# Optimization experiments

Measured on AMD Instinct MI355X. Metric: run time of the kernel, lower is better.

The kernel has to match this reference:

```python
"""One inference step of a single-layer hybrid decoder (parallel pooling + retention branches merged by
sigmoid gates, then a ConvFFN-style gated MLP), with Gemma-2 sandwich RMSNorm around both sub-layers.

Inputs:
  x_prompt   (BATCH, SEQ, D_MODEL)            new sequences, positions 0..SEQ-1
  x_sample   (DEC_BATCH, DEC_SEQ, D_MODEL)    new tokens at positions PAST_LEN..PAST_LEN+DEC_SEQ-1
  state_pool (DEC_BATCH, POOL_MAX-1, D_POOL)  last 15 pooling-branch input rows
  state_ret  (DEC_BATCH, N_HEADS, DK, DV)     retention recurrent state
  state_conv (DEC_BATCH, CONV_K-1, 2*D_FF)    last 2 up-projected FFN rows
  weights    (see setup_inputs)
Outputs (tuple):
  y_prompt        (BATCH, SEQ, D_MODEL)
  y_sample        (DEC_BATCH, DEC_SEQ, D_MODEL)
  new_pool_prompt (BATCH, POOL_MAX-1, D_POOL)
  new_ret_prompt  (BATCH, N_HEADS, DK, DV)
  new_conv_prompt (BATCH, CONV_K-1, 2*D_FF)
  new_pool_sample (DEC_BATCH, POOL_MAX-1, D_POOL)
  new_ret_sample  (DEC_BATCH, N_HEADS, DK, DV)
  new_conv_sample (DEC_BATCH, CONV_K-1, 2*D_FF)
"""
import jax, jax.numpy as jnp
from jax import lax

D_MODEL = 2048
BATCH = 4
SEQ = 2048
DEPTH = 1
DEC_BATCH = 128
DEC_SEQ = 8
PAST_LEN = 16384

POOL_WINDOWS = (2, 4, 8, 16)
POOL_MAX = 16
D_POOL = D_MODEL // 2
POOL_GROUP = D_POOL // 4
POOL_OUT_GROUP = D_MODEL // 4
N_HEADS = 8
DK = 128
DV = 256
D_QK = N_HEADS * DK
D_V = N_HEADS * DV
RET_CHUNK = 128
ROPE_BASE = 10000.0
D_FF = 5632
CONV_K = 3
EPS = 1e-6

IN_SPLITS = (D_POOL, D_QK, D_QK, D_V, D_V, D_MODEL, D_MODEL)
N_IN = sum(IN_SPLITS)


def _split_points(sizes):
    pts, acc = [], 0
    for s in sizes[:-1]:
        acc += s
        pts.append(acc)
    return pts


def rmsnorm(x, g):
    x32 = x.astype(jnp.float32)
    y = x32 * lax.rsqrt(jnp.mean(x32 * x32, axis=-1, keepdims=True) + EPS)
    return (y * g.astype(jnp.float32)).astype(x.dtype)


def rotary(x, pos):
    half = DK // 2
    theta = ROPE_BASE ** (-jnp.arange(half, dtype=jnp.float32) / half)
    ang = pos.astype(jnp.float32)[:, None] * theta[None, :]
    cos = jnp.cos(ang)[None, :, None, :]
    sin = jnp.sin(ang)[None, :, None, :]
    x32 = x.astype(jnp.float32)
    x1, x2 = x32[..., :half], x32[..., half:]
    return jnp.concatenate([x1 * cos - x2 * sin, x2 * cos + x1 * sin], axis=-1)


def pool_mix(u_ext, pos, w_pool, pool_scale):
    """u_ext: (B, POOL_MAX-1+L, D_POOL) with POOL_MAX-1 preceding rows; trailing-window mean minus token."""
    P = POOL_MAX
    L = u_ext.shape[1] - (P - 1)
    u32 = u_ext.astype(jnp.float32)
    cz = jnp.concatenate([jnp.zeros_like(u32[:, :1]), jnp.cumsum(u32, axis=1)], axis=1)
    u = u32[:, P - 1:]
    outs = []
    for g, w in enumerate(POOL_WINDOWS):
        sl = slice(g * POOL_GROUP, (g + 1) * POOL_GROUP)
        wsum = cz[:, P:P + L, sl] - cz[:, P - w:P - w + L, sl]
        cnt = jnp.minimum(w, pos + 1).astype(jnp.float32)[None, :, None]
        z = wsum / cnt - u[:, :, sl]
        outs.append(jnp.einsum('bld,de->ble', z, w_pool[g].astype(jnp.float32)))
    a = jnp.concatenate(outs, axis=-1) * pool_scale.astype(jnp.float32)
    return a.astype(u_ext.dtype)


def retention(q, k, v, state0):
    """Chunkwise-recurrent retention, exact per-token causal: o_n = sum_{m<=n} gamma^(n-m) (q_n.k_m) v_m.
    q,k: (B,L,H,DK) f32, v: (B,L,H,DV) f32, state0: (B,H,DK,DV)."""
    B, L = q.shape[0], q.shape[1]
    C = RET_CHUNK if L % RET_CHUNK == 0 else L
    n = L // C
    log_g = jnp.log(1.0 - 2.0 ** (-5.0 - jnp.arange(N_HEADS, dtype=jnp.float32)))
    idx = jnp.arange(C, dtype=jnp.float32)
    rel = idx[:, None] - idx[None, :]
    dmask = jnp.where(rel >= 0, jnp.exp(jnp.maximum(rel, 0.0)[None] * log_g[:, None, None]), 0.0)
    xi = jnp.exp((idx + 1.0)[None, :] * log_g[:, None])
    zeta = jnp.exp((C - 1.0 - idx)[None, :] * log_g[:, None])
    g_c = jnp.exp(C * log_g)

    def to_chunks(t):
        d = t.shape[-1]
        return t.reshape(B, n, C, N_HEADS, d).transpose(1, 0, 3, 2, 4)

    def step(R, inp):
        qc, kc, vc = inp
        s = jnp.einsum('bhid,bhjd->bhij', qc, kc) * dmask[None]
        o = jnp.einsum('bhij,bhjv->bhiv', s, vc) + \
            jnp.einsum('bhid,bhdv->bhiv', qc, R) * xi[None, :, :, None]
        R = R * g_c[None, :, None, None] + \
            jnp.einsum('bhjd,bhjv->bhdv', kc * zeta[None, :, :, None], vc)
        return R, o

    R, o = lax.scan(step, state0.astype(jnp.float32), (to_chunks(q), to_chunks(k), to_chunks(v)))
    o = o.transpose(1, 0, 3, 2, 4).reshape(B, L, N_HEADS, DV)
    return o, R


def causal_dwconv(u_ext, conv_w, conv_b):
    L = u_ext.shape[1] - (CONV_K - 1)
    y = conv_b[None, None, :]
    for j in range(CONV_K):
        y = y + u_ext[:, j:j + L] * conv_w[j][None, None, :]
    return y


def layer(x, pos, pool_buf, ret_state, conv_buf,
          g_pre_mix, w_in, w_pool, pool_scale, gn_gain, w_out, g_post_mix,
          g_pre_ffn, w_up, conv_w, conv_b, w_down, g_post_ffn):
    B, L, _ = x.shape
    h = rmsnorm(x, g_pre_mix)
    proj = jnp.einsum('bld,dn->bln', h, w_in)
    u_pool, q, k, v, g_ret, g_a, g_r = jnp.split(proj, _split_points(IN_SPLITS), axis=-1)

    pool_ext = jnp.concatenate([pool_buf.astype(u_pool.dtype), u_pool], axis=1)
    a = pool_mix(pool_ext, pos, w_pool, pool_scale)

    q = rotary(q.reshape(B, L, N_HEADS, DK), pos)
    k = rotary(k.reshape(B, L, N_HEADS, DK), pos) * (DK ** -0.5)
    v = v.reshape(B, L, N_HEADS, DV).astype(jnp.float32)
    o, R = retention(q, k, v, ret_state)
    mu = jnp.mean(o, axis=-1, keepdims=True)
    var = jnp.mean(jnp.square(o - mu), axis=-1, keepdims=True)
    o = ((o - mu) * lax.rsqrt(var + EPS)).reshape(B, L, D_V) * gn_gain.astype(jnp.float32)
    r = (jax.nn.silu(g_ret.astype(jnp.float32)) * o).astype(x.dtype)

    m = jax.nn.sigmoid(g_a) * a + jax.nn.sigmoid(g_r) * r
    x1 = x + rmsnorm(jnp.einsum('bld,de->ble', m, w_out), g_post_mix)

    h2 = rmsnorm(x1, g_pre_ffn)
    up = jnp.einsum('bld,df->blf', h2, w_up)
    up_ext = jnp.concatenate([conv_buf.astype(up.dtype), up], axis=1)
    c = causal_dwconv(up_ext, conv_w, conv_b)
    val, gate = c[..., :D_FF], c[..., D_FF:]
    f = jnp.einsum('blf,fd->bld', jax.nn.gelu(gate, approximate=True) * val, w_down)
    y = x1 + rmsnorm(f, g_post_ffn)

    new_pool = pool_ext[:, -(POOL_MAX - 1):]
    new_conv = up_ext[:, -(CONV_K - 1):]
    return y, new_pool, R.astype(x.dtype), new_conv


def setup_inputs(seed: int = 0) -> dict:
    key = jax.random.key(seed)
    ks = jax.random.split(key, 20)
    f32 = jnp.float32
    nrm = lambda k, s: jax.random.normal(k, s, f32)
    return {
        "x_prompt": nrm(ks[0], (BATCH, SEQ, D_MODEL)),
        "x_sample": nrm(ks[1], (DEC_BATCH, DEC_SEQ, D_MODEL)),
        "state_pool": nrm(ks[2], (DEC_BATCH, POOL_MAX - 1, D_POOL)),
        "state_ret": 0.1 * nrm(ks[3], (DEC_BATCH, N_HEADS, DK, DV)),
        "state_conv": nrm(ks[4], (DEC_BATCH, CONV_K - 1, 2 * D_FF)),
        "g_pre_mix": 1.0 + 0.02 * nrm(ks[5], (D_MODEL,)),
        "w_in": nrm(ks[6], (D_MODEL, N_IN)) * D_MODEL ** -0.5,
        "w_pool": nrm(ks[7], (4, POOL_GROUP, POOL_OUT_GROUP)) * POOL_GROUP ** -0.5,
        "pool_scale": 1.0 + 0.1 * nrm(ks[8], (D_MODEL,)),
        "gn_gain": 1.0 + 0.02 * nrm(ks[9], (D_V,)),
        "w_out": nrm(ks[10], (D_MODEL, D_MODEL)) * D_MODEL ** -0.5,
        "g_post_mix": 1.0 + 0.02 * nrm(ks[11], (D_MODEL,)),
        "g_pre_ffn": 1.0 + 0.02 * nrm(ks[12], (D_MODEL,)),
        "w_up": nrm(ks[13], (D_MODEL, 2 * D_FF)) * D_MODEL ** -0.5,
        "conv_w": nrm(ks[14], (CONV_K, 2 * D_FF)) * CONV_K ** -0.5,
        "conv_b": 0.01 * nrm(ks[15], (2 * D_FF,)),
        "w_down": nrm(ks[16], (D_FF, D_MODEL)) * D_FF ** -0.5,
        "g_post_ffn": 1.0 + 0.02 * nrm(ks[17], (D_MODEL,)),
    }


def reference(x_prompt, x_sample, state_pool, state_ret, state_conv,
              g_pre_mix, w_in, w_pool, pool_scale, gn_gain, w_out, g_post_mix,
              g_pre_ffn, w_up, conv_w, conv_b, w_down, g_post_ffn):
    weights = (g_pre_mix, w_in, w_pool, pool_scale, gn_gain, w_out, g_post_mix,
               g_pre_ffn, w_up, conv_w, conv_b, w_down, g_post_ffn)
    Bp, Lp = x_prompt.shape[0], x_prompt.shape[1]
    Ls = x_sample.shape[1]
    pos_p = jnp.arange(Lp, dtype=jnp.int32)
    pos_s = PAST_LEN + jnp.arange(Ls, dtype=jnp.int32)

    yp, sp_pool, sp_ret, sp_conv = x_prompt, None, None, None
    ys, ss_pool, ss_ret, ss_conv = x_sample, None, None, None
    for _ in range(DEPTH):
        yp, sp_pool, sp_ret, sp_conv = layer(
            yp, pos_p,
            jnp.zeros((Bp, POOL_MAX - 1, D_POOL), x_prompt.dtype),
            jnp.zeros((Bp, N_HEADS, DK, DV), x_prompt.dtype),
            jnp.zeros((Bp, CONV_K - 1, 2 * D_FF), x_prompt.dtype),
            *weights)
        ys, ss_pool, ss_ret, ss_conv = layer(
            ys, pos_s, state_pool, state_ret, state_conv, *weights)
    return (yp, ys, sp_pool, sp_ret, sp_conv, ss_pool, ss_ret, ss_conv)
```

## Files before the change

### kernel.hip

```cpp
#include <hip/hip_runtime.h>
#include <cstdio>
#include <cstdint>
namespace pg8 {
#define PG8_LAS __attribute__((address_space(3)))
typedef unsigned short bf16_t;
typedef short bf16x8 __attribute__((ext_vector_type(8)));
typedef float f32x4 __attribute__((ext_vector_type(4)));
typedef unsigned u32x4 __attribute__((ext_vector_type(4)));
constexpr int BM = 256, BK = 64, HALF = 128, HTB = HALF * BK * 2  , STAGE_BYTES = 8 * HTB, NXCD = 8, WGM = 2;

__host__ __device__ __forceinline__ int lds_byte(int r, int c) { const int st = (r >> 4) * 2 + (c >> 5), rr = r & 15, cc = c & 31, ob = rr * 64 + cc * 2; return st * 1024 + (ob ^ (((ob >> 9) & 1) << 5)); }
__host__ __device__ __forceinline__ void stage_rc(int b, int& R, int& C) { const int st = b / 1024, sb = b % 1024, swz = sb ^ (((sb >> 9) & 1) << 5); R = (st >> 1) * 16 + swz / 64; C = (st & 1) * 32 + (swz % 64) / 2; }
__host__ __device__ __forceinline__ int perm32(int rho) { const int n = rho >> 4, i = rho & 15; return 8 * (i >> 2) + 4 * n + (i & 3); }

struct Unit { int pm, pn, k0, nt, np, piece, slot; };
struct Gemm { const bf16_t* A; const bf16_t* Bt; int M, N, K; };

struct StaticOrder {
    int nM, nN, nwg, G, c;
    __host__ __device__ void init(int M, int N, int G_, int c_) { nM = M / BM; nN = N / BM; nwg = nM * nN; G = G_; c = c_; }
    __host__ __device__ bool next(int i, Unit& u) const {
        const long L = (long)i * G + c; if (L >= nwg) return false;
        int wgid = (int)L;
#ifndef ORDER_NOREMAP
        { const int q = nwg / NXCD, r = nwg % NXCD, xcd = wgid % NXCD, off = wgid / NXCD; wgid = (xcd < r ? xcd * (q + 1) : r * (q + 1) + (xcd - r) * q) + off; }
#endif
        const int nig = WGM * nN, gid = wgid / nig, fm = gid * WGM, gsz = (nM - fm) < WGM ? (nM - fm) : WGM;
        u.pm = fm + ((wgid % nig) % gsz); u.pn = (wgid % nig) / gsz; return true;
    }
    __device__ __forceinline__ void a_ready(const Unit&) const {}
    __device__ __forceinline__ void done(const Unit&) const {}
};


struct HybridOrder {
    int nM, nN, nwg, G, c, ntk, nfull, nrem, np;
    __host__ __device__ void init(int M, int N, int K, int G_, int c_, bool allow_split = true) {
        nM = M / BM; nN = N / BM; nwg = nM * nN; G = G_; c = c_; ntk = K / BK; nfull = nwg / G; nrem = nwg - nfull * G; np = 0;
        if (allow_split && nrem > 0 && (G % NXCD) == 0) { const int grp = (nrem + NXCD - 1) / NXCD; int p = (G / NXCD) / grp; const int maxp = ntk / 4; if (p > maxp) p = maxp; if (p > 8) p = 8; if (p >= 2) np = p; }
    }
    __host__ __device__ void map(long L, Unit& u) const {
        int wgid = (int)L;
#ifndef ORDER_NOREMAP
        { const int q = nwg / NXCD, r = nwg % NXCD, xcd = wgid % NXCD, off = wgid / NXCD; wgid = (xcd < r ? xcd * (q + 1) : r * (q + 1) + (xcd - r) * q) + off; }
#endif
        const int nig = WGM * nN, gid = wgid / nig, fm = gid * WGM, gsz = (nM - fm) < WGM ? (nM - fm) : WGM;
        u.pm = fm + ((wgid % nig) % gsz); u.pn = (wgid % nig) / gsz; u.k0 = 0; u.nt = ntk; u.np = 0; u.piece = 0; u.slot = 0;
    }
    __host__ __device__ bool next(int i, Unit& u) const {
        if (i < nfull) { map((long)i * G + c, u); return true; }
        if (i > nfull || nrem == 0) return false;
        if (np == 0) { if (c >= nrem) return false; map((long)nfull * G + c, u); return true; }
        const int x = c % NXCD, j = c / NXCD, grp = j / np, p = j - grp * np, r = grp * NXCD + x;
        if (r >= nrem) return false;
        map((long)nfull * G + r, u);
        const int pairs = ntk / 2, base = pairs / np, extra = pairs - base * np, first_big = np - extra;
        const int start = p * base + (p > first_big ? p - first_big : 0), len = base + (p >= first_big ? 1 : 0);
        u.k0 = 2 * start; u.nt = 2 * len; u.np = np; u.piece = p; u.slot = r; return true;
    }
    __device__ __forceinline__ void a_ready(const Unit&) const {}
    __device__ __forceinline__ void done(const Unit&) const {}
};
struct SplitCtx { float* slabs; unsigned* cnt; };

__device__ __forceinline__ unsigned cvt_pk_bf16(float lo, float hi) { unsigned r; asm volatile("v_cvt_pk_bf16_f32 %0, %1, %2" : "=v"(r) : "v"(lo), "v"(hi)); return r; }
typedef float f32x2 __attribute__((ext_vector_type(2)));
__device__ __forceinline__ f32x2 gelu_pk(f32x2 v) {
    const f32x2 av = __builtin_elementwise_abs(v), d = av * 0.2316418882f + 1.0f;
    f32x2 t; t.x = __builtin_amdgcn_rcpf(d.x); t.y = __builtin_amdgcn_rcpf(d.y);
    f32x2 q = t * 0.5307027145f + (-0.7265760135f); q = q * t + 0.7107068705f; q = q * t + (-0.142248368f); q = q * t + 0.127414796f; q = q * t;
    const f32x2 s = (v * v) * (-0.72134752044f);
    f32x2 e; e.x = __builtin_amdgcn_exp2f(s.x); e.y = __builtin_amdgcn_exp2f(s.y);
    const f32x2 m = v * (q * e), r = v - m;
    f32x2 o; o.x = v.x < 0.f ? m.x : r.x; o.y = v.y < 0.f ? m.y : r.y; return o;
}

template <int ACT> struct EpiBf16 {
    static constexpr bool PERM = true, AFTER_DRAIN = false;
    bf16_t* O; int ldc;
    __device__ __forceinline__ void tri(const f32x4 v0, const f32x4 v1, const Unit& u, int ai, int bj, int m, int wr, int wc, int fr, int fq) const {
        bf16_t* p = O + (size_t)(u.pm * BM + ai * HALF + wr * 64 + m * 16 + fr) * ldc + u.pn * BM + bj * HALF + wc * 32 + 8 * fq;
        u32x4 w; w.x = cvt_pk_bf16(v0[0], v0[1]); w.y = cvt_pk_bf16(v0[2], v0[3]); w.z = cvt_pk_bf16(v1[0], v1[1]); w.w = cvt_pk_bf16(v1[2], v1[3]);
        *(u32x4*)p = w;
    }
    __device__ __forceinline__ void operator()(const f32x4 (&acc)[2][2][4][2], const Unit& u, int wr, int wc, int fr, int fq) const {
#pragma unroll
        for (int ai = 0; ai < 2; ++ai)
#pragma unroll
            for (int m = 0; m < 4; ++m)
#pragma unroll
                for (int bj = 0; bj < 2; ++bj) tri(acc[ai][bj][m][0], acc[ai][bj][m][1], u, ai, bj, m, wr, wc, fr, fq);
    }
};
struct EpiF32 {
    static constexpr bool PERM = false, AFTER_DRAIN = false;
    float* C; int ldc;
    __device__ __forceinline__ void tri(const f32x4 v0, const f32x4 v1, const Unit& u, int ai, int bj, int m, int wr, int wc, int fr, int fq) const {
        float* p = C + (size_t)(u.pm * BM + ai * HALF + wr * 64 + m * 16 + fr) * ldc + u.pn * BM + bj * HALF + wc * 32 + 4 * fq;
        *(f32x4*)p = v0; *(f32x4*)(p + 16) = v1;
    }
    __device__ __forceinline__ void operator()(const f32x4 (&acc)[2][2][4][2], const Unit& u, int wr, int wc, int fr, int fq) const {
#pragma unroll
        for (int ai = 0; ai < 2; ++ai)
#pragma unroll
            for (int m = 0; m < 4; ++m)
#pragma unroll
                for (int bj = 0; bj < 2; ++bj) tri(acc[ai][bj][m][0], acc[ai][bj][m][1], u, ai, bj, m, wr, wc, fr, fq);
    }
};
typedef unsigned u32x2 __attribute__((ext_vector_type(2)));
__device__ __forceinline__ f32x4 bf4_to_f32(u32x2 x) { f32x4 o; o[0] = __builtin_bit_cast(float, x.x << 16); o[1] = __builtin_bit_cast(float, x.x & 0xffff0000u); o[2] = __builtin_bit_cast(float, x.y << 16); o[3] = __builtin_bit_cast(float, x.y & 0xffff0000u); return o; }
template <int NP, class Epi> __device__ __forceinline__ void split_epilogue(const f32x4 (&acc)[2][2][4][2], const Unit& u, const Epi& E, const SplitCtx& X, int tid, int wr, int wc, int fr, int fq) {
    constexpr int SLAB = 32 * 512 * 8;
    const __amdgpu_buffer_rsrc_t rs = __builtin_amdgcn_make_buffer_rsrc((void*)((char*)X.slabs + (size_t)(u.slot * u.np) * SLAB), 0, u.np * SLAB, 0x00020000);
    {
        const int so = u.piece * SLAB;
#pragma unroll
        for (int r = 0; r < 32; ++r) { const f32x4 v = acc[r >> 4][(r >> 3) & 1][(r >> 1) & 3][r & 1]; u32x2 w; w.x = cvt_pk_bf16(v[0], v[1]); w.y = cvt_pk_bf16(v[2], v[3]);
            __builtin_amdgcn_raw_buffer_store_b64(w, rs, (unsigned)(tid * 8), so + r * 4096, 16); }
    }
    asm volatile("s_waitcnt vmcnt(0)" ::: "memory");
    asm volatile("" ::: "memory"); __builtin_amdgcn_s_barrier(); asm volatile("" ::: "memory");
    if (tid == 0) {
        unsigned* cw = X.cnt + 64 * u.slot;
        (void)__hip_atomic_fetch_add(cw, 1u, __ATOMIC_RELAXED, __HIP_MEMORY_SCOPE_AGENT);
        unsigned sp = 0;
        while (__hip_atomic_load(cw, __ATOMIC_RELAXED, __HIP_MEMORY_SCOPE_AGENT) < (unsigned)u.np) { __builtin_amdgcn_s_sleep(1); if (++sp > (1u << 24)) break; }
        __builtin_amdgcn_fence(__ATOMIC_ACQUIRE, "agent");
        asm volatile("s_waitcnt vmcnt(0)" ::: "memory");
    }
    asm volatile("" ::: "memory"); __builtin_amdgcn_s_barrier(); asm volatile("" ::: "memory");
    const int q0 = (16 * u.piece) / u.np, q1 = (16 * (u.piece + 1)) / u.np;
#pragma unroll 1
    for (int q = q0; q < q1; ++q) {
        const unsigned vo = (unsigned)(tid * 8 + q * 8192);
        f32x4 v0 = (f32x4){0.f, 0.f, 0.f, 0.f}, v1 = v0;
        if (u.np == NP) {
            u32x2 t0[NP], t1[NP];
#pragma unroll
            for (int pp = 0; pp < NP; ++pp) { t0[pp] = __builtin_amdgcn_raw_buffer_load_b64(rs, vo, pp * SLAB, 0); t1[pp] = __builtin_amdgcn_raw_buffer_load_b64(rs, vo, pp * SLAB + 4096, 0); }
#pragma unroll
            for (int pp = 0; pp < NP; ++pp) { v0 += bf4_to_f32(t0[pp]); v1 += bf4_to_f32(t1[pp]); }
        } else {
            for (int pp = 0; pp < u.np; ++pp) { v0 += bf4_to_f32(__builtin_amdgcn_raw_buffer_load_b64(rs, vo, pp * SLAB, 0)); v1 += bf4_to_f32(__builtin_amdgcn_raw_buffer_load_b64(rs, vo, pp * SLAB + 4096, 0)); }
        }
        E.tri(v0, v1, u, q >> 3, (q >> 2) & 1, q & 3, wr, wc, fr, fq);
    }
}
template <class Epi, class Sched, bool ALIGN_EPI = false, bool SP2 = false, int NP = 8>
__device__ __forceinline__ void gemm_phase(PG8_LAS unsigned char* lds, const Gemm g, const Sched& S, const Epi& E, const SplitCtx& X) {
    int tid_ = threadIdx.x; asm volatile("" : "+v"(tid_));
    const int tid = tid_, wid = __builtin_amdgcn_readfirstlane(tid >> 6), lane = tid & 63, wr = wid >> 2, wc = wid & 3, fr = lane & 15, fq = lane >> 4;
    const int K = g.K;
    unsigned voffA[2], voffB[2];
#pragma unroll
    for (int i = 0; i < 2; ++i) { int R, C; stage_rc(tid * 16 + i * 8192, R, C); const int Rb = Epi::PERM ? ((R & ~31) + perm32(R & 31)) : R;
        voffA[i] = (unsigned)(R * K + C) * 2u; voffB[i] = (unsigned)(Rb * K + C) * 2u; }
    const size_t kstep = (size_t)(BK * 2);
    const size_t hstep = (size_t)HALF * K * 2;
    const size_t tstep = 2 * hstep;
    const unsigned ldsw = (unsigned)wid * 1024u;
    const int aoff = lds_byte(wr * 64 + fr, fq * 8), boff = lds_byte(wc * 32 + fr, fq * 8);
#define PG8_SA(b, h) (((b) * 2 + (h)) * HTB)
#define PG8_SB(b, h) ((4 + (b) * 2 + (h)) * HTB)
#define PG8_STAGE(bufoff, gbase, voff) do { _Pragma("unroll") for (int _i = 0; _i < 2; ++_i) \
        __builtin_amdgcn_global_load_lds((const unsigned*)((const char*)(gbase) + (voff)[_i]), (PG8_LAS unsigned*)(lds + (bufoff) + ldsw + _i * 8192), 16, 0, 0); } while (0)
#define PG8_LDA(dst, b, h) do { _Pragma("unroll") for (int m = 0; m < 4; ++m) _Pragma("unroll") for (int k = 0; k < 2; ++k) dst[m][k] = *(const PG8_LAS bf16x8*)(lds + PG8_SA(b, h) + aoff + m * 2048 + k * 1024); } while (0)
#define PG8_LDB(dst, b, h) do { _Pragma("unroll") for (int n = 0; n < 2; ++n) _Pragma("unroll") for (int k = 0; k < 2; ++k) dst[n][k] = *(const PG8_LAS bf16x8*)(lds + PG8_SB(b, h) + boff + n * 2048 + k * 1024); } while (0)
#define PG8_MMA(ai, bj, At, Bt) do { __builtin_amdgcn_s_setprio(1); _Pragma("unroll") for (int m = 0; m < 4; ++m) _Pragma("unroll") for (int n = 0; n < 2; ++n) _Pragma("unroll") for (int k = 0; k < 2; ++k) \
        acc[ai][bj][m][n] = __builtin_amdgcn_mfma_f32_16x16x32_bf16(Bt[n][k], At[m][k], acc[ai][bj][m][n], 0, 0, 0); __builtin_amdgcn_s_setprio(0); } while (0)
#define PG8_WAIT_V(n) asm volatile("s_waitcnt vmcnt(" #n ")" ::: "memory")
#define PG8_WAIT_L(n) asm volatile("s_waitcnt lgkmcnt(" #n ")" ::: "memory")
#define PG8_BAR __builtin_amdgcn_s_barrier()
#define PG8_SCHED __builtin_amdgcn_sched_barrier(0)
    Unit cur, nxt; int ui = 0;
    if (!S.next(0, cur)) return;
    f32x4 acc[2][2][4][2];
#pragma unroll
    for (int a = 0; a < 2; ++a)
#pragma unroll
        for (int b = 0; b < 2; ++b)
#pragma unroll
            for (int m = 0; m < 4; ++m)
#pragma unroll
                for (int n = 0; n < 2; ++n) acc[a][b][m][n] = (f32x4){0.f, 0.f, 0.f, 0.f};
    bf16x8 At[4][2], B0[2][2], B1[2][2];
    const char* cA = (const char*)g.A + (size_t)cur.pm * tstep + (size_t)cur.k0 * kstep; const char* cB = (const char*)g.Bt + (size_t)cur.pn * tstep + (size_t)cur.k0 * kstep;
    S.a_ready(cur);
    if constexpr (SP2) {
        PG8_STAGE(PG8_SB(0, 0), cB, voffB); PG8_STAGE(PG8_SB(0, 1), cB + hstep, voffB); PG8_STAGE(PG8_SA(0, 0), cA, voffA); PG8_STAGE(PG8_SA(0, 1), cA + hstep, voffA);
        if (wr == 1) PG8_BAR;
        PG8_WAIT_V(2); PG8_BAR;
        PG8_STAGE(PG8_SB(1, 0), cB + kstep, voffB); PG8_STAGE(PG8_SA(1, 0), cA + kstep, voffA); PG8_STAGE(PG8_SB(1, 1), cB + hstep + kstep, voffB);
        PG8_WAIT_V(6); PG8_BAR;
    } else {
        PG8_STAGE(PG8_SB(0, 0), cB, voffB); PG8_STAGE(PG8_SA(0, 0), cA, voffA); PG8_STAGE(PG8_SB(0, 1), cB + hstep, voffB); PG8_STAGE(PG8_SA(0, 1), cA + hstep, voffA);
        if (wr == 1) PG8_BAR;
        PG8_WAIT_V(4); PG8_BAR;
        PG8_STAGE(PG8_SB(1, 0), cB + kstep, voffB); PG8_STAGE(PG8_SA(1, 0), cA + kstep, voffA); PG8_STAGE(PG8_SB(1, 1), cB + hstep + kstep, voffB);
        PG8_WAIT_V(6); PG8_BAR;
    }
    for (;;) {
        const bool has_next = S.next(ui + 1, nxt);
        const char* nA = has_next ? (const char*)g.A + (size_t)nxt.pm * tstep + (size_t)nxt.k0 * kstep : cA; const char* nB = has_next ? (const char*)g.Bt + (size_t)nxt.pn * tstep + (size_t)nxt.k0 * kstep : cB;
        const int nt = cur.nt;
        for (int t = 0; t < nt; t += 2) {
            const bool last = (t == nt - 2);
            const char* a1 = cA + (size_t)(t + 1) * kstep;
            const char* a2 = last ? nA : cA + (size_t)(t + 2) * kstep; const char* b2 = last ? nB : cB + (size_t)(t + 2) * kstep;
            const char* a3 = a2 + kstep; const char* b3 = b2 + kstep;
            if (last && has_next) S.a_ready(nxt);
            if constexpr (SP2) {
            PG8_LDB(B0, 0, 0); PG8_LDB(B1, 0, 1); PG8_SCHED; PG8_LDA(At, 0, 0); PG8_STAGE(PG8_SA(1, 1), a1 + hstep, voffA);
            PG8_WAIT_V(8); PG8_WAIT_L(0); PG8_BAR; PG8_MMA(0, 0, At, B0); PG8_MMA(0, 1, At, B1); PG8_BAR; PG8_SCHED;
            PG8_LDA(At, 0, 1); PG8_STAGE(PG8_SB(0, 0), b2, voffB); PG8_STAGE(PG8_SB(0, 1), b2 + hstep, voffB); PG8_STAGE(PG8_SA(0, 0), a2, voffA);
            PG8_WAIT_V(8); PG8_WAIT_L(0); PG8_BAR; PG8_MMA(1, 0, At, B0); PG8_MMA(1, 1, At, B1); PG8_BAR; PG8_SCHED;
            PG8_LDB(B0, 1, 0); PG8_LDB(B1, 1, 1); PG8_SCHED; PG8_LDA(At, 1, 0); PG8_STAGE(PG8_SA(0, 1), a2 + hstep, voffA);
            PG8_WAIT_V(8); PG8_WAIT_L(0); PG8_BAR; PG8_MMA(0, 0, At, B0); PG8_MMA(0, 1, At, B1); PG8_BAR; PG8_SCHED;
            PG8_LDA(At, 1, 1); PG8_STAGE(PG8_SB(1, 0), b3, voffB); PG8_STAGE(PG8_SB(1, 1), b3 + hstep, voffB); PG8_STAGE(PG8_SA(1, 0), a3, voffA);
            PG8_WAIT_V(8); PG8_WAIT_L(0); PG8_BAR; PG8_MMA(1, 0, At, B0); PG8_MMA(1, 1, At, B1); PG8_BAR; PG8_SCHED;
            } else {
            PG8_LDB(B0, 0, 0); PG8_SCHED; PG8_LDA(At, 0, 0); PG8_STAGE(PG8_SA(1, 1), a1 + hstep, voffA);
            PG8_WAIT_L(8); PG8_BAR; PG8_WAIT_L(0); PG8_MMA(0, 0, At, B0); PG8_BAR; PG8_SCHED;
            PG8_LDB(B1, 0, 1); PG8_STAGE(PG8_SB(0, 0), b2, voffB);
            PG8_BAR; PG8_WAIT_L(0); PG8_MMA(0, 1, At, B1); PG8_BAR;
            PG8_LDA(At, 0, 1); PG8_STAGE(PG8_SA(0, 0), a2, voffA);
            PG8_BAR; PG8_WAIT_L(0); PG8_MMA(1, 0, At, B0); PG8_BAR; PG8_SCHED;
            PG8_STAGE(PG8_SB(0, 1), b2 + hstep, voffB);
            PG8_WAIT_V(6); PG8_BAR; PG8_MMA(1, 1, At, B1); PG8_BAR;
            PG8_LDB(B0, 1, 0); PG8_SCHED; PG8_LDA(At, 1, 0); PG8_STAGE(PG8_SA(0, 1), a2 + hstep, voffA);
            PG8_WAIT_L(8); PG8_BAR; PG8_WAIT_L(0); PG8_MMA(0, 0, At, B0); PG8_BAR; PG8_SCHED;
            PG8_LDB(B1, 1, 1); PG8_STAGE(PG8_SB(1, 0), b3, voffB);
            PG8_BAR; PG8_WAIT_L(0); PG8_MMA(0, 1, At, B1); PG8_BAR;
            PG8_LDA(At, 1, 1); PG8_STAGE(PG8_SA(1, 0), a3, voffA);
            PG8_BAR; PG8_WAIT_L(0); PG8_MMA(1, 0, At, B0); PG8_BAR; PG8_SCHED;
            PG8_STAGE(PG8_SB(1, 1), b3 + hstep, voffB);
            PG8_WAIT_V(6); PG8_BAR; PG8_MMA(1, 1, At, B1); PG8_BAR;
            }
        }
        if constexpr (ALIGN_EPI) { if (wr == 0) PG8_BAR; }
        if constexpr (!Epi::AFTER_DRAIN) { if (cur.np > 0) split_epilogue<NP>(acc, cur, E, X, tid, wr, wc, fr, fq); else E(acc, cur, wr, wc, fr, fq); S.done(cur); }
        if (!has_next) break;
#pragma unroll
        for (int a = 0; a < 2; ++a)
#pragma unroll
            for (int b = 0; b < 2; ++b)
#pragma unroll
                for (int m = 0; m < 4; ++m)
#pragma unroll
                    for (int n = 0; n < 2; ++n) acc[a][b][m][n] = (f32x4){0.f, 0.f, 0.f, 0.f};
        cur = nxt; cA = nA; cB = nB; ++ui;
        if constexpr (ALIGN_EPI) { if (wr == 1) PG8_BAR; }
    }
    PG8_WAIT_V(0);
    if constexpr (!ALIGN_EPI) { if (wr == 0) PG8_BAR; }
    PG8_BAR;
    if constexpr (Epi::AFTER_DRAIN) { E.fused(acc, cur, wr, wc, fr, fq, lds, wid, lane); S.done(cur); }
#undef PG8_SA
#undef PG8_SB
#undef PG8_STAGE
#undef PG8_LDA
#undef PG8_LDB
#undef PG8_MMA
#undef PG8_WAIT_V
#undef PG8_WAIT_L
#undef PG8_BAR
#undef PG8_SCHED
}
}

#ifndef PG8_SP2
#define PG8_SP2 true
#endif
#ifndef PG8_ALIGN
#define PG8_ALIGN true
#endif
#ifndef DUP_PHASE
#define DUP_PHASE -1
#endif
#ifndef MK_N_LAUNCHES
#define MK_N_LAUNCHES 1
#endif
constexpr int NWAVES = 8;
constexpr int N_PHASES = 10;
constexpr int N_LAUNCHES = MK_N_LAUNCHES;

constexpr int MP = 8192, MS = 1024, M = MP + MS;
constexpr int D = 2048, NIN = 11264, FF = 5632, FF2 = 11264;
constexpr int NH = 8, DK = 128, DVH = 256;
constexpr int C_POOL = 0, C_Q = 1024, C_K = 2048, C_V = 3072, C_GRET = 5120, C_GA = 7168, C_GR = 9216;
constexpr float EPS = 1e-6f;
constexpr int NS = 4, DVS = DVH / NS;
constexpr size_t O_Y = 0, O_POOLP = 18874368, O_RETP = 18935808, O_CONVP = 19984384, O_POOLS = 20074496, O_RETS = 22040576, O_CONVS = 55595008, O_END = 58478592;

constexpr size_t MiB = 1u << 20;
constexpr size_t WS_CTL = 0, CTL_ZERO_BYTES = 128 * 1024;
constexpr size_t WS_WIN = 1 * MiB, WS_WUP = 45 * MiB, WS_WDN = 89 * MiB, WS_WOUT = 111 * MiB, WS_WPOOL = 119 * MiB;
constexpr size_t WS_ROPE = 120 * MiB;
constexpr size_t WS_XN = 122 * MiB;
constexpr size_t WS_PROJ = 158 * MiB;
constexpr size_t WS_O = 356 * MiB, WS_AP = 392 * MiB, WS_MM = 428 * MiB;
constexpr size_t WS_SP16 = 464 * MiB;
constexpr size_t WS_X1 = 468 * MiB;
constexpr size_t WS_END = 504 * MiB;
constexpr int CW_TMO = 0, CW_CODE = 1, CW_Q2 = 64, CW_QW = 2048, CW_BAR = 4096, CW_SPLIT = 8192;
static_assert((CW_SPLIT + 4 * 4096) * 4 <= (int)CTL_ZERO_BYTES && CW_BAR + 3456 <= CW_SPLIT, "control words inside the per-call memset");
constexpr size_t WS_SLAB_A = 356 * MiB, WS_SLAB_B = 230 * MiB;

constexpr int LDS_BYTES = 147456, LDSCTL_OFF = 143360;

#define GAS __attribute__((address_space(1)))
#define LAS __attribute__((address_space(3)))
typedef unsigned short bf16;
typedef unsigned v4u __attribute__((ext_vector_type(4)));
typedef unsigned v2u __attribute__((ext_vector_type(2)));
typedef float f32x4 __attribute__((ext_vector_type(4)));
typedef short bf16x8 __attribute__((ext_vector_type(8)));
#define RLX_AGENT __ATOMIC_RELAXED, __HIP_MEMORY_SCOPE_AGENT
#define LDS_WAIT() asm volatile("s_waitcnt lgkmcnt(0)" ::: "memory")
#define VM_WAIT() asm volatile("s_waitcnt vmcnt(0)" ::: "memory")
__device__ __forceinline__ unsigned pk2(float lo, float hi) { return pg8::cvt_pk_bf16(lo, hi); }
__device__ __forceinline__ float bflo(unsigned u) { return __uint_as_float(u << 16); }
__device__ __forceinline__ float bfhi(unsigned u) { return __uint_as_float(u & 0xffff0000u); }
__device__ __forceinline__ void unpack8(v4u x, float (&f)[8]) { f[0] = bflo(x.x); f[1] = bfhi(x.x); f[2] = bflo(x.y); f[3] = bfhi(x.y); f[4] = bflo(x.z); f[5] = bfhi(x.z); f[6] = bflo(x.w); f[7] = bfhi(x.w); }
__device__ __forceinline__ v4u pack8(const float (&f)[8]) { v4u o; o.x = pk2(f[0], f[1]); o.y = pk2(f[2], f[3]); o.z = pk2(f[4], f[5]); o.w = pk2(f[6], f[7]); return o; }
__device__ __forceinline__ v2u pack4(f32x4 a) { v2u o; o.x = pk2(a[0], a[1]); o.y = pk2(a[2], a[3]); return o; }
__device__ __forceinline__ float sigmoidf_(float x) { return __builtin_amdgcn_rcpf(1.0f + __expf(-x)); }
__device__ __forceinline__ float wave_sum(float v) {
#pragma unroll
    for (int o = 1; o < 64; o <<= 1) v += __shfl_xor(v, o);
    return v;
}
__device__ __forceinline__ bf16x8 as_bf16x8(v4u x) { return __builtin_bit_cast(bf16x8, x); }
#define MFMA16(a, b, c) __builtin_amdgcn_mfma_f32_16x16x32_bf16((a), (b), (c), 0, 0, 0)

#define XB_TMO      128
#define XB_XCNT(j)  (256  + 64 * (j))
#define XB_XSUB(j)  (1280 + 64 * (j))
#define XB_XGEN(j)  (2304 + 64 * (j))
#define XB_TOP      3328
#define XB_TOPGEN   3392
#define XCD_BAR_WORDS 3456
#define XB_SPIN_CAP (1u << 22)
__device__ __forceinline__ unsigned xb_ld(unsigned* p)              { return __hip_atomic_load(p, __ATOMIC_RELAXED, __HIP_MEMORY_SCOPE_AGENT); }
__device__ __forceinline__ unsigned xb_add(unsigned* p, unsigned v) { return __hip_atomic_fetch_add(p, v, __ATOMIC_RELAXED, __HIP_MEMORY_SCOPE_AGENT); }
__device__ __forceinline__ unsigned xb_xcc_id() { return (unsigned)__builtin_amdgcn_s_getreg((3 << 11) | 20) & 0xFu; }
#define XB_SPIN(cond, bar) do { unsigned _sp = 0; while (cond) { __builtin_amdgcn_s_sleep(1); \
    if ((++_sp & 255u) == 0u) { if (xb_ld(&(bar)[XB_TMO])) break; if (_sp > XB_SPIN_CAP) { atomicAdd(&(bar)[XB_TMO], 1u); break; } } } } while (0)
struct XcdBarrier { unsigned* bar; unsigned x; volatile LAS unsigned* st; };
__device__ __forceinline__ XcdBarrier xcd_barrier_post(unsigned* bar, volatile LAS unsigned* st) {
    XcdBarrier b; b.bar = bar; b.x = xb_xcc_id(); b.st = st;
    if (threadIdx.x == 0) (void)xb_add(&bar[XB_XCNT(b.x)], 1u);
    return b;
}
__device__ __forceinline__ void xcd_barrier_complete(unsigned* bar, unsigned x, unsigned& nloc, unsigned& nx) {
    const unsigned G = gridDim.x * gridDim.y * gridDim.z;
    unsigned sum, cnt, mine, sp = 0u;
    for (;;) {
        sum = 0u; cnt = 0u; mine = 0u;
#pragma unroll
        for (unsigned j = 0; j < 16; ++j) { const unsigned c = xb_ld(&bar[XB_XCNT(j)]); sum += c; cnt += (c > 0u) ? 1u : 0u; mine = (j == x) ? c : mine; }
        if (sum == G) break;
        __builtin_amdgcn_s_sleep(1);
        if ((++sp & 255u) == 0u) { if (xb_ld(&bar[XB_TMO])) break; if (sp > XB_SPIN_CAP) { atomicAdd(&bar[XB_TMO], 1u); break; } }
    }
    nloc = mine > 0u ? mine : 1u; nx = cnt > 0u ? cnt : 1u;
}
__device__ __forceinline__ void xcd_barrier(const XcdBarrier& b) {
    asm volatile("s_waitcnt vmcnt(0)" ::: "memory");
    __syncthreads();
    if (threadIdx.x == 0) {
        unsigned* bar = b.bar;
        __builtin_amdgcn_s_waitcnt(0);
        unsigned nloc = b.st[0], nx = b.st[1];
        if (nloc == 0u) { xcd_barrier_complete(bar, b.x, nloc, nx); b.st[0] = nloc; b.st[1] = nx; }
        const unsigned old = xb_add(&bar[XB_XSUB(b.x)], 1u);
        const unsigned gen = old / nloc;
        if (old + 1u == (gen + 1u) * nloc) {
            __builtin_amdgcn_fence(__ATOMIC_RELEASE, "agent");
            asm volatile("s_waitcnt vmcnt(0)" ::: "memory");
            const unsigned og = xb_add(&bar[XB_TOP], 1u);
            const unsigned tg = og / nx;
            if (og + 1u == (tg + 1u) * nx) xb_add(&bar[XB_TOPGEN], 1u);
            else XB_SPIN(xb_ld(&bar[XB_TOPGEN]) == tg, bar);
            __builtin_amdgcn_fence(__ATOMIC_ACQUIRE, "agent");
            xb_add(&bar[XB_XGEN(b.x)], 1u);
            asm volatile("s_waitcnt vmcnt(0)" ::: "memory");
        } else {
            XB_SPIN(xb_ld(&bar[XB_XGEN(b.x)]) == gen, bar);
            __builtin_amdgcn_fence(__ATOMIC_ACQUIRE, "agent");
            asm volatile("s_waitcnt vmcnt(0)" ::: "memory");
        }
    }
    __syncthreads();
}

struct Frame {
    LAS unsigned char* lds;
    volatile LAS unsigned* MISC;
    unsigned* ctl;
    int tid, lane, wave, G, gw, NGW;
    const float *xp, *xs, *state_pool, *state_ret, *state_conv, *g_pre_mix, *w_in, *w_pool, *pool_scale, *gn_gain, *w_out, *g_post_mix, *g_pre_ffn, *w_up, *conv_w, *conv_b, *w_down, *g_post_ffn;
    float* out;
    bf16 *WIN, *WUP, *WDN, *WOUT, *WPOOL, *XN, *PROJ, *UP, *OB, *AP, *MM, *ACT;
    float *ROPE_C, *ROPE_S;
    bf16 *SP16, *MOB, *X1B;
};
__device__ __forceinline__ const float* xrow(const Frame& F, int m) { return m < MP ? F.xp + (size_t)m * D : F.xs + (size_t)(m - MP) * D; }

__host__ __device__ __forceinline__ int unperm_d(int p) { const int g8 = p >> 3, e = p & 7; return e < 4 ? 4 * g8 + e : 64 + 4 * g8 + (e - 4); }
__device__ __forceinline__ void p0_transpose_item(const float* W, int K, int N, bf16* WT, LAS float* scr, int item, int lane, bool permqk = false) {
    const int nblk = N / 32, kb = item / nblk, nb = item % nblk, k0 = 64 * kb, n0 = 32 * nb;
    int src = n0 + (lane & 31); if (permqk && src >= C_Q && src < C_V) src = (src & ~127) + unperm_d(src & 127);
#pragma unroll 8
    for (int i = 0; i < 32; ++i) { const int kk = 2 * i + (lane >> 5); scr[kk * 33 + (lane & 31)] = __builtin_nontemporal_load(W + (size_t)(k0 + kk) * N + src); }
    LDS_WAIT(); asm volatile("" ::: "memory");
    const int c = lane & 7;
#pragma unroll
    for (int j = 0; j < 4; ++j) { const int n = (lane >> 3) + 8 * j; const LAS float* s = scr + (8 * c) * 33 + n;
        v4u o; o.x = pk2(s[0 * 33], s[1 * 33]); o.y = pk2(s[2 * 33], s[3 * 33]); o.z = pk2(s[4 * 33], s[5 * 33]); o.w = pk2(s[6 * 33], s[7 * 33]);
        *(v4u*)(WT + (size_t)(n0 + n) * K + k0 + 8 * c) = o; }
    LDS_WAIT(); asm volatile("" ::: "memory");
}
__device__ __forceinline__ void rms_row_to_bf16(const float* xr_, const float* g, bf16* orow, int lane) {
    const f32x4* xr = (const f32x4*)xr_ + lane; const f32x4* gr = (const f32x4*)g + lane;
    f32x4 v[8]; float s = 0.f;
#pragma unroll
    for (int j = 0; j < 8; ++j) { v[j] = __builtin_nontemporal_load(xr + 64 * j); s += (v[j].x * v[j].x + v[j].y * v[j].y) + (v[j].z * v[j].z + v[j].w * v[j].w); }
    const float rs = 1.0f / sqrtf(wave_sum(s) * (1.f / D) + EPS);
    v2u* o8 = (v2u*)orow + lane;
#pragma unroll
    for (int j = 0; j < 8; ++j) { const f32x4 gg = gr[64 * j]; v2u o; o.x = pk2(v[j].x * rs * gg.x, v[j].y * rs * gg.y); o.y = pk2(v[j].z * rs * gg.z, v[j].w * rs * gg.w); o8[64 * j] = o; }
}
__device__ __forceinline__ void p0_deferred_weights(Frame& F, LAS float* scr) {
    constexpr int I_UP = (D / 64) * (FF2 / 32), I_DN = (FF / 64) * (D / 32), I_OUT = (D / 64) * (D / 32), I_PL = (256 / 64) * (512 / 32);
    constexpr int NITEMS = I_UP + I_DN + I_OUT + 4 * I_PL, CHUNK = 2, NQ = 16, PERQ = NITEMS / NQ;
    static_assert(NITEMS % NQ == 0 && PERQ % CHUNK == 0, "deferred-weight queue split");
    const int qi = blockIdx.x & (NQ - 1);
    for (;;) {
        int base = 0;
        if (F.lane == 0) base = (int)__hip_atomic_fetch_add(F.ctl + CW_QW + 64 * qi, (unsigned)CHUNK, RLX_AGENT);
        base = __builtin_amdgcn_readfirstlane(base);
        if (base >= PERQ) break;
        base += qi * PERQ;
        for (int it = base; it < base + CHUNK; ++it) {
            int r = it;
            if (r < I_UP) { p0_transpose_item(F.w_up, D, FF2, F.WUP, scr, r, F.lane); continue; } r -= I_UP;
            if (r < I_DN) { p0_transpose_item(F.w_down, FF, D, F.WDN, scr, r, F.lane); continue; } r -= I_DN;
            if (r < I_OUT) { p0_transpose_item(F.w_out, D, D, F.WOUT, scr, r, F.lane); continue; } r -= I_OUT;
            const int g = r / I_PL; r -= g * I_PL;
            p0_transpose_item(F.w_pool + (size_t)g * 256 * 512, 256, 512, F.WPOOL + (size_t)g * 512 * 256, scr, r, F.lane);
        }
    }
}
__device__ __forceinline__ void p0_prologue(Frame& F) {
    LAS float* scr = (LAS float*)(F.lds + F.wave * 16384);
    constexpr int I_IN = (D / 64) * (NIN / 32);
    for (int it = F.gw; it < I_IN; it += F.NGW) p0_transpose_item(F.w_in, D, NIN, F.WIN, scr, it, F.lane, true);
    for (int m = F.NGW - 1 - F.gw; m < M; m += F.NGW) rms_row_to_bf16(xrow(F, m), F.g_pre_mix, F.XN + (size_t)m * D, F.lane);
    for (int idx = blockIdx.x * 512 + F.tid; idx < 128 * 15 * 1024 / 4; idx += F.G * 512) { const f32x4 v = ((const f32x4*)F.state_pool)[idx]; ((v2u*)F.SP16)[idx] = pack4(v); }
    for (int idx = blockIdx.x * 512 + F.tid; idx < 2056 * 64; idx += F.G * 512) {
        const int row = idx >> 6, i = idx & 63; const int pos = row < 2048 ? row : 16384 + (row - 2048);
        double th = 1.0; for (int k = 0; k < i; ++k) th *= 0.8659643233600653;
        const double a = (double)pos * th;
        const double kd = rint(a * 0.6366197723675814);
        double y = fma(-kd, 1.57079632679489655800e+00, a); y = fma(-kd, 6.12323399573676603587e-17, y);
        const int k4 = ((int)kd) & 3; const double y2 = y * y;
        const double sp = y * (1.0 + y2 * (-1.0 / 6 + y2 * (1.0 / 120 + y2 * (-1.0 / 5040 + y2 * (1.0 / 362880 + y2 * (-1.0 / 39916800 + y2 * (1.0 / 6227020800.0)))))));
        const double cp = 1.0 + y2 * (-0.5 + y2 * (1.0 / 24 + y2 * (-1.0 / 720 + y2 * (1.0 / 40320 + y2 * (-1.0 / 3628800 + y2 * (1.0 / 479001600 + y2 * (-1.0 / 87178291200.0)))))));
        double sn, cs;
        if (k4 == 0) { sn = sp; cs = cp; } else if (k4 == 1) { sn = cp; cs = -sp; } else if (k4 == 2) { sn = -sp; cs = -cp; } else { sn = -cp; cs = sp; }
        F.ROPE_C[idx] = (float)cs; F.ROPE_S[idx] = (float)sn;
    }
}

constexpr float KSCALE = 0.08838834764831845f;
struct EpiProj {
    static constexpr bool PERM = true, AFTER_DRAIN = false;
    bf16* O; const float* rc; const float* rs;
    __device__ __forceinline__ void tri(f32x4 v0, f32x4 v1, const pg8::Unit& u, int ai, int bj, int m, int wr, int wc, int fr, int fq) const {
        const int row = u.pm * 256 + ai * 128 + wr * 64 + m * 16 + fr, col = u.pn * 256 + bj * 128 + wc * 32 + 8 * fq;
        if (u.pn >= 4 && u.pn < 12) {
            const int h = ((u.pn & 3) << 1) + bj;
            int prow, tl; if (row < MP) { const int t = row & 2047; prow = t; tl = t & 127; } else { tl = row & 7; prow = 2048 + tl; }
            const int g8 = 4 * wc + fq;
            const f32x4 c = *(const f32x4*)(rc + prow * 64 + 4 * g8), sn = *(const f32x4*)(rs + prow * 64 + 4 * g8);
            const float lg2 = __log2f(1.0f - __builtin_amdgcn_exp2f(-5.0f - (float)h));
            const float sc = u.pn >= 8 ? KSCALE * __builtin_amdgcn_exp2f(-lg2 * (float)tl) : __builtin_amdgcn_exp2f(lg2 * (float)tl);
            const f32x4 y1 = (v0 * c - v1 * sn) * sc, y2 = (v1 * c + v0 * sn) * sc;
            v0 = y1; v1 = y2;
        }
        v4u w4; w4.x = pk2(v0[0], v0[1]); w4.y = pk2(v0[2], v0[3]); w4.z = pk2(v1[0], v1[1]); w4.w = pk2(v1[2], v1[3]);
        *(v4u*)(O + (size_t)row * NIN + col) = w4;
    }
    __device__ __forceinline__ void operator()(const f32x4 (&acc)[2][2][4][2], const pg8::Unit& u, int wr, int wc, int fr, int fq) const {
#pragma unroll
        for (int ai = 0; ai < 2; ++ai)
#pragma unroll
            for (int m = 0; m < 4; ++m)
#pragma unroll
                for (int bj = 0; bj < 2; ++bj) tri(acc[ai][bj][m][0], acc[ai][bj][m][1], u, ai, bj, m, wr, wc, fr, fq);
    }
};

typedef short s16x4 __attribute__((ext_vector_type(4)));
__device__ __forceinline__ bf16x8 tr16x2(const LAS unsigned char* p0, const LAS unsigned char* p1) {
    const s16x4 a = __builtin_amdgcn_ds_read_tr16_b64_v4i16((LAS s16x4*)p0), b = __builtin_amdgcn_ds_read_tr16_b64_v4i16((LAS s16x4*)p1);
    return __builtin_shufflevector(a, b, 0, 1, 2, 3, 4, 5, 6, 7);
}
static_assert(DVS == 64, "chain staging below assumes 64-wide value slices");
constexpr int QI_LD = 136, VI_LD = DVS + 8;
constexpr int QI_OFF = 0, KI_OFF = 34816, VI_OFF = 69632, RT_OFF = VI_OFF + 128 * VI_LD * 2, CH_END = RT_OFF + DVS * QI_LD * 2;
static_assert(CH_END <= LDSCTL_OFF, "chain LDS");
__device__ __forceinline__ void chain_unit(Frame& F, int unit) {
    const int s = unit % NS, h = (unit / NS) & 7, b = unit / (NS * 8);
    int tid_ = F.tid; asm volatile("" : "+v"(tid_));
    const int tid = tid_, lane = tid & 63, w = F.wave, fr = lane & 15, fq = lane >> 4, tq = (lane & 15) >> 2, tp = lane & 3;
    LAS unsigned char* L = F.lds;
    const float lg2 = __log2f(1.0f - __builtin_amdgcn_exp2f(-5.0f - (float)h));
    const float gam = __builtin_amdgcn_exp2f(lg2), g127 = __builtin_amdgcn_exp2f(127.f * lg2);
    for (int i = tid; i < DVS * QI_LD * 2 / 16; i += 512) *(LAS v4u*)(L + RT_OFF + i * 16) = (v4u){0u, 0u, 0u, 0u};
    f32x4 Racc[4];
#pragma unroll
    for (int i = 0; i < 4; ++i) Racc[i] = (f32x4){0.f, 0.f, 0.f, 0.f};
    const int vt_r = w & 3, dg = w >> 2;
    const bf16* pbase = F.PROJ + ((size_t)b * 2048) * NIN;
    v4u sq[4], sk[4], sv[2];
#define CH_ISSUE(c) do { const bf16* pr_ = pbase + (size_t)((c) * 128) * NIN; \
        _Pragma("unroll") for (int i_ = 0; i_ < 4; ++i_) { const int ci = tid + 512 * i_, j = ci >> 4, ch = ci & 15; sq[i_] = *(const v4u*)(pr_ + (size_t)j * NIN + C_Q + h * 128 + 8 * ch); sk[i_] = *(const v4u*)(pr_ + (size_t)j * NIN + C_K + h * 128 + 8 * ch); } \
        _Pragma("unroll") for (int i_ = 0; i_ < 2; ++i_) { const int ci = tid + 512 * i_, j = ci >> 3, ch = ci & 7; sv[i_] = *(const v4u*)(pr_ + (size_t)j * NIN + C_V + h * DVH + s * DVS + 8 * ch); } } while (0)
#define CH_WRITE() do { \
        _Pragma("unroll") for (int i_ = 0; i_ < 4; ++i_) { const int ci = tid + 512 * i_, j = ci >> 4, ch = ci & 15; *(LAS v4u*)(L + QI_OFF + (j * QI_LD + 8 * ch) * 2) = sq[i_]; *(LAS v4u*)(L + KI_OFF + (j * QI_LD + 8 * ch) * 2) = sk[i_]; } \
        _Pragma("unroll") for (int i_ = 0; i_ < 2; ++i_) { const int ci = tid + 512 * i_, j = ci >> 3, ch = ci & 7; *(LAS v4u*)(L + VI_OFF + (j * VI_LD + 8 * ch) * 2) = sv[i_]; } } while (0)
    CH_ISSUE(0);
#pragma unroll 1
    for (int c = 0; c < 16; ++c) {
        const size_t mrow0 = (size_t)b * 2048 + c * 128;
        CH_WRITE();
        __syncthreads();
        if (c + 1 < 16) CH_ISSUE(c + 1);
        {
            bf16x8 afr[4];
#pragma unroll
            for (int kk = 0; kk < 4; ++kk) afr[kk] = *(const LAS bf16x8*)(L + QI_OFF + ((16 * w + fr) * QI_LD + 32 * kk + 8 * fq) * 2);
            f32x4 oacc[4];
#pragma unroll
            for (int vt = 0; vt < 4; ++vt) {
                f32x4 acc = (f32x4){0.f, 0.f, 0.f, 0.f};
#pragma unroll
                for (int kk = 0; kk < 4; ++kk) { const bf16x8 rf = *(const LAS bf16x8*)(L + RT_OFF + ((16 * vt + fr) * QI_LD + 32 * kk + 8 * fq) * 2); acc = MFMA16(rf, afr[kk], acc); }
                oacc[vt] = acc * gam;
            }
            const int i_ = 16 * w + fr, nkk = (w >> 1) + 1;
#pragma unroll 1
            for (int kk = 0; kk < nkk; ++kk) {
                f32x4 s0 = (f32x4){0.f, 0.f, 0.f, 0.f}, s1 = s0;
                const LAS unsigned char* kb = L + KI_OFF + ((32 * kk + fr) * QI_LD + 8 * fq) * 2;
#pragma unroll
                for (int k2 = 0; k2 < 4; ++k2) {
                    const bf16x8 kf0 = *(const LAS bf16x8*)(kb + 64 * k2), kf1 = *(const LAS bf16x8*)(kb + 16 * QI_LD * 2 + 64 * k2);
                    s0 = MFMA16(kf0, afr[k2], s0); s1 = MFMA16(kf1, afr[k2], s1);
                }
                float pv[8];
#pragma unroll
                for (int e = 0; e < 4; ++e) { const int dd0 = i_ - (32 * kk + 4 * fq + e); pv[e] = dd0 >= 0 ? s0[e] : 0.f; pv[4 + e] = dd0 >= 16 ? s1[e] : 0.f; }
                const bf16x8 pf = as_bf16x8(pack8(pv));
                const LAS unsigned char* vb = L + VI_OFF + ((32 * kk + 4 * fq + tq) * VI_LD + 4 * tp) * 2;
#pragma unroll
                for (int vt = 0; vt < 4; ++vt) oacc[vt] = MFMA16(tr16x2(vb + 32 * vt, vb + 16 * VI_LD * 2 + 32 * vt), pf, oacc[vt]);
            }
            bf16* orow = F.OB + (mrow0 + 16 * w + fr) * D + h * DVH + s * DVS + 4 * fq;
#pragma unroll
            for (int vt = 0; vt < 4; ++vt) *(v2u*)(orow + 16 * vt) = pack4(oacc[vt]);
        }
#pragma unroll
        for (int di = 0; di < 4; ++di) {
            const int dt = dg * 4 + di;
            f32x4 acc = Racc[di] * gam;
#pragma unroll
            for (int kk = 0; kk < 4; ++kk) {
                const LAS unsigned char* ka = L + KI_OFF + ((32 * kk + 8 * fq + tq) * QI_LD + 16 * dt + 4 * tp) * 2;
                const LAS unsigned char* va = L + VI_OFF + ((32 * kk + 8 * fq + tq) * VI_LD + 16 * vt_r + 4 * tp) * 2;
                acc = MFMA16(tr16x2(ka, ka + 4 * QI_LD * 2), tr16x2(va, va + 4 * VI_LD * 2), acc);
            }
            Racc[di] = acc * g127;
        }
        __syncthreads();
#pragma unroll
        for (int di = 0; di < 4; ++di) { const int dt = dg * 4 + di; *(LAS v2u*)(L + RT_OFF + ((16 * vt_r + fr) * QI_LD + 16 * dt + 4 * fq) * 2) = pack4(Racc[di]); }
    }
#undef CH_ISSUE
#undef CH_WRITE
    float* ro = F.out + O_RETP + ((size_t)(b * 8 + h) * 128) * DVH + s * DVS + 16 * vt_r + fr;
#pragma unroll
    for (int di = 0; di < 4; ++di) { const int dt = dg * 4 + di;
#pragma unroll
        for (int r = 0; r < 4; ++r) ro[(size_t)unperm_d(16 * dt + 4 * fq + r) * DVH] = Racc[di][r]; }
}

constexpr int SQ_OFF = 0, SKZ_OFF = 4096, SK_OFF = 8192, SV_OFF = 12288, SS_OFF = 20480, SRED_OFF = 24576;
__device__ __forceinline__ void sample_unit(Frame& F, int unit) {
    const int h = unit & 7, b = unit >> 3;
    int tid_ = F.tid; asm volatile("" : "+v"(tid_));
    const int tid = tid_, lane = tid & 63, w = F.wave;
    LAS unsigned char* L = F.lds;
    LAS float* qT = (LAS float*)(L + SQ_OFF); LAS float* kzT = (LAS float*)(L + SKZ_OFF); LAS float* kS = (LAS float*)(L + SK_OFF);
    LAS float* vs = (LAS float*)(L + SV_OFF); LAS float* ss = (LAS float*)(L + SS_OFF); LAS float* red = (LAS float*)(L + SRED_OFF);
    const float lg2 = __log2f(1.0f - __builtin_amdgcn_exp2f(-5.0f - (float)h));
    const float gam = __builtin_amdgcn_exp2f(lg2), g7 = __builtin_amdgcn_exp2f(7.f * lg2), g8c = __builtin_amdgcn_exp2f(8.f * lg2);
    const size_t mrow0 = (size_t)MP + (size_t)b * 8;
    const float* Rin = F.state_ret + ((size_t)(b * 8 + h) * 128) * DVH + 4 * lane;
    float* Rout = F.out + O_RETS + ((size_t)(b * 8 + h) * 128) * DVH + 4 * lane;
    f32x4 r0[16];
#pragma unroll
    for (int dd = 0; dd < 16; ++dd) r0[dd] = __builtin_nontemporal_load((const f32x4*)(Rin + (size_t)(16 * w + dd) * DVH));
    if (tid < 256) {
        const int qk = tid >> 7, it = tid & 127, i = it >> 4, ch = it & 15;
        float f[8]; unpack8(*(const v4u*)(F.PROJ + (mrow0 + i) * NIN + (qk ? C_K : C_Q) + h * 128 + 8 * ch), f);
#pragma unroll
        for (int e = 0; e < 8; ++e) { const int d = e < 4 ? 4 * ch + e : 64 + 4 * ch + (e - 4);
            if (qk == 0) qT[d * 8 + i] = f[e]; else { kS[i * 128 + d] = f[e]; kzT[d * 8 + i] = f[e] * g7; } }
    } else {
        const int it = tid - 256, j = it >> 5, g = it & 31;
        float f[8]; unpack8(*(const v4u*)(F.PROJ + (mrow0 + j) * NIN + C_V + h * DVH + 8 * g), f);
#pragma unroll
        for (int e = 0; e < 8; ++e) vs[j * 256 + 8 * g + e] = f[e];
    }
    __syncthreads();
    {
        const int pr = tid >> 3, part = tid & 7, i = pr >> 3, j = pr & 7; float dot = 0.f;
#pragma unroll
        for (int dd = 0; dd < 16; ++dd) { const int d = 16 * part + dd; dot += qT[d * 8 + i] * kS[j * 128 + d]; }
        dot += __shfl_xor(dot, 1); dot += __shfl_xor(dot, 2); dot += __shfl_xor(dot, 4);
        if (part == 0) ss[i * 8 + j] = (i >= j) ? dot : 0.f;
    }
    {
        f32x4 vreg[8], oacc[8];
#pragma unroll
        for (int j = 0; j < 8; ++j) { vreg[j] = *(const LAS f32x4*)(vs + j * 256 + 4 * lane); oacc[j] = (f32x4){0.f, 0.f, 0.f, 0.f}; }
#pragma unroll
        for (int dd = 0; dd < 16; ++dd) {
            const int d = 16 * w + dd;
            const f32x4 qa = *(const LAS f32x4*)(qT + d * 8), qb = *(const LAS f32x4*)(qT + d * 8 + 4), ka = *(const LAS f32x4*)(kzT + d * 8), kb = *(const LAS f32x4*)(kzT + d * 8 + 4);
            f32x4 rn = r0[dd] * g8c;
            rn += ka.x * vreg[0]; rn += ka.y * vreg[1]; rn += ka.z * vreg[2]; rn += ka.w * vreg[3]; rn += kb.x * vreg[4]; rn += kb.y * vreg[5]; rn += kb.z * vreg[6]; rn += kb.w * vreg[7];
            __builtin_nontemporal_store(rn, (f32x4*)(Rout + (size_t)d * DVH));
            oacc[0] += qa.x * r0[dd]; oacc[1] += qa.y * r0[dd]; oacc[2] += qa.z * r0[dd]; oacc[3] += qa.w * r0[dd];
            oacc[4] += qb.x * r0[dd]; oacc[5] += qb.y * r0[dd]; oacc[6] += qb.z * r0[dd]; oacc[7] += qb.w * r0[dd];
        }
#pragma unroll
        for (int i = 0; i < 8; ++i) *(LAS f32x4*)(red + (w * 8 + i) * 256 + 4 * lane) = oacc[i];
    }
    __syncthreads();
    {
        const int i = tid >> 6, l = tid & 63;
        f32x4 tot = (f32x4){0.f, 0.f, 0.f, 0.f};
#pragma unroll
        for (int ww = 0; ww < 8; ++ww) tot += *(const LAS f32x4*)(red + (ww * 8 + i) * 256 + 4 * l);
        tot = tot * gam;
#pragma unroll
        for (int j = 0; j < 8; ++j) tot += ss[i * 8 + j] * *(const LAS f32x4*)(vs + j * 256 + 4 * l);
        *(v2u*)(F.OB + (mrow0 + i) * D + h * DVH + 4 * l) = pack4(tot);
    }
}

constexpr int Z_LD = 264;
template <int W, int IB> __device__ __forceinline__ void pool_z(Frame& F, int g, int m0, int tid) {
    LAS unsigned char* L = F.lds;
#pragma unroll 1
    for (int it0 = tid; it0 < 4096; it0 += 512 * IB) {
        v4u raw[IB][W]; bool ok[IB][W];
#pragma unroll
        for (int ib = 0; ib < IB; ++ib) {
            const int it = it0 + 512 * ib, j = it >> 5, c8 = it & 31, m = m0 + j, col = C_POOL + 256 * g + 8 * c8;
#pragma unroll
            for (int k = 0; k < W; ++k) {
                const bf16* p;
                if (m < MP) { const int t = m & 2047; ok[ib][k] = t - k >= 0; p = F.PROJ + (size_t)(ok[ib][k] ? m - k : m) * NIN + col; }
                else { const int ms = m - MP, bb = ms >> 3, i = ms & 7, ee = 15 + i - k; ok[ib][k] = true;
                    const bf16* p1 = F.PROJ + (size_t)(MP + bb * 8 + (ee >= 15 ? ee - 15 : 0)) * NIN + col; const bf16* p2 = F.SP16 + ((size_t)bb * 15 + (ee < 15 ? ee : 0)) * 1024 + 256 * g + 8 * c8;
                    p = ee >= 15 ? p1 : p2; }
                raw[ib][k] = *(const v4u*)p;
            }
        }
#pragma unroll
        for (int ib = 0; ib < IB; ++ib) {
            const int it = it0 + 512 * ib, j = it >> 5, c8 = it & 31, m = m0 + j;
            float sum[8], cur[8], f[8];
            unpack8(raw[ib][0], cur);
#pragma unroll
            for (int e = 0; e < 8; ++e) sum[e] = cur[e];
#pragma unroll
            for (int k = 1; k < W; ++k) { unpack8(raw[ib][k], f);
#pragma unroll
                for (int e = 0; e < 8; ++e) sum[e] += ok[ib][k] ? f[e] : 0.f; }
            int cn = W; if (m < MP) { const int t = m & 2047; cn = W < t + 1 ? W : t + 1; }
            const float ic = 1.0f / (float)cn;
#pragma unroll
            for (int e = 0; e < 8; ++e) f[e] = sum[e] * ic - cur[e];
            *(LAS v4u*)(L + (j * Z_LD + 8 * c8) * 2) = pack8(f);
        }
    }
}
__device__ __forceinline__ void pool_unit(Frame& F, int unit) {
    const int g = unit & 3, tile = unit >> 2, m0 = tile * 128;
    int tid_ = F.tid; asm volatile("" : "+v"(tid_));
    const int tid = tid_, lane = tid & 63, w = F.wave, fr = lane & 15, fq = lane >> 4;
    LAS unsigned char* L = F.lds;
    bf16x8 bfr[4][8];
    {
        const bf16* wt = F.WPOOL + ((size_t)g * 512 + 64 * w + fr) * 256 + 8 * fq;
#pragma unroll
        for (int et = 0; et < 4; ++et)
#pragma unroll
            for (int kk = 0; kk < 8; ++kk) bfr[et][kk] = *(const bf16x8*)(wt + (size_t)(16 * et) * 256 + 32 * kk);
    }
    if (m0 >= MP) {
        if (g == 0) pool_z<2, 4>(F, g, m0, tid); else if (g == 1) pool_z<4, 4>(F, g, m0, tid); else if (g == 2) pool_z<8, 2>(F, g, m0, tid); else pool_z<16, 1>(F, g, m0, tid);
    } else {
        constexpr int UT_OFF = 128 * Z_LD * 2;
        static_assert(UT_OFF + 143 * Z_LD * 2 <= LDSCTL_OFF, "pool LDS");
        const bool seq0 = (m0 & 2047) == 0;
        const bf16* src = F.PROJ + (size_t)(m0 - 15) * NIN + C_POOL + 256 * g;
#pragma unroll
        for (int i = 0; i < 9; ++i) { const int ci = tid + 512 * i;
            if (ci < 143 * 32) { const int rw = ci >> 5, c8 = ci & 31; v4u v = (v4u){0u, 0u, 0u, 0u}; if (!(seq0 && rw < 15)) v = *(const v4u*)(src + (size_t)rw * NIN + 8 * c8);
                *(LAS v4u*)(L + UT_OFF + (rw * Z_LD + 8 * c8) * 2) = v; } }
        __syncthreads();
        const int W = 2 << g, c8 = tid & 31, j0 = (tid >> 5) * 8;
        const LAS unsigned char* up = L + UT_OFF + ((15 + j0) * Z_LD + 8 * c8) * 2;
        float sum[8], f[8], cur[8];
#pragma unroll
        for (int e = 0; e < 8; ++e) sum[e] = 0.f;
        for (int k = 1; k < W; ++k) { unpack8(*(const LAS v4u*)(up - k * Z_LD * 2), f);
#pragma unroll
            for (int e = 0; e < 8; ++e) sum[e] += f[e]; }
        const int t0 = (m0 & 2047) + j0;
#pragma unroll
        for (int j = 0; j < 8; ++j) {
            unpack8(*(const LAS v4u*)(up + j * Z_LD * 2), cur);
#pragma unroll
            for (int e = 0; e < 8; ++e) sum[e] += cur[e];
            const int t = t0 + j; const float ic = 1.0f / (float)(W < t + 1 ? W : t + 1);
#pragma unroll
            for (int e = 0; e < 8; ++e) f[e] = sum[e] * ic - cur[e];
            *(LAS v4u*)(L + ((j0 + j) * Z_LD + 8 * c8) * 2) = pack8(f);
            unpack8(*(const LAS v4u*)(up + (j + 1 - W) * Z_LD * 2), f);
#pragma unroll
            for (int e = 0; e < 8; ++e) sum[e] -= f[e];
        }
    }
    __syncthreads();
    f32x4 sc[4];
#pragma unroll
    for (int et = 0; et < 4; ++et) sc[et] = *(const f32x4*)(F.pool_scale + 512 * g + 64 * w + 16 * et + 4 * fq);
#pragma unroll 1
    for (int rt = 0; rt < 8; ++rt) {
        bf16x8 afr[8];
#pragma unroll
        for (int kk = 0; kk < 8; ++kk) afr[kk] = *(const LAS bf16x8*)(L + ((16 * rt + fr) * Z_LD + 32 * kk + 8 * fq) * 2);
        bf16* orow = F.AP + (size_t)(m0 + 16 * rt + fr) * D + 512 * g + 64 * w + 4 * fq;
#pragma unroll
        for (int et = 0; et < 4; ++et) {
            f32x4 acc = (f32x4){0.f, 0.f, 0.f, 0.f};
#pragma unroll
            for (int kk = 0; kk < 8; ++kk) acc = MFMA16(bfr[et][kk], afr[kk], acc);
            *(v2u*)(orow + 16 * et) = pack4(acc * sc[et]);
        }
    }
}
constexpr int N_CHAIN = 4 * 8 * NS, N_POOLU = (M / 128) * 4, N_SAMP = 128 * 8, N_P2 = N_CHAIN + N_POOLU + N_SAMP;
__device__ __forceinline__ void p2_mixers(Frame& F, int rep) {
    const int mode = rep >> 4, lo = mode == 2 ? N_CHAIN : (mode == 3 ? N_CHAIN + N_POOLU : 0), hi = mode == 1 ? N_CHAIN : (mode == 2 ? N_CHAIN + N_POOLU : N_P2);
    const bool static_chain = mode == 0 && (F.G % 8) == 0 && F.G >= N_CHAIN && NS == 4;
    if (static_chain && (int)blockIdx.x < N_CHAIN) { __syncthreads(); const int c = (int)blockIdx.x, slot = c >> 3, bh = (c & 7) + 8 * (slot >> 2); chain_unit(F, bh * NS + (slot & 3)); }
    unsigned nxt_ = 0;
    if (F.tid == 0) nxt_ = __hip_atomic_fetch_add(F.ctl + CW_Q2 + 64 * (rep & 15), 1u, RLX_AGENT);
    for (;;) {
        __syncthreads();
        if (F.tid == 0) F.MISC[0] = nxt_;
        __syncthreads();
        const int u = (int)F.MISC[0] + (static_chain ? N_CHAIN : lo);
        if (u >= hi) break;
        if (F.tid == 0) nxt_ = __hip_atomic_fetch_add(F.ctl + CW_Q2 + 64 * (rep & 15), 1u, RLX_AGENT);
        if (u < N_CHAIN) chain_unit(F, u);
        else if (u < N_CHAIN + N_POOLU) pool_unit(F, u - N_CHAIN);
        else sample_unit(F, u - N_CHAIN - N_POOLU);
    }
}

__device__ __forceinline__ void ld8f(const float* p, float (&o)[8]) { const f32x4 a = *(const f32x4*)p, b = *(const f32x4*)(p + 4); o[0] = a.x; o[1] = a.y; o[2] = a.z; o[3] = a.w; o[4] = b.x; o[5] = b.y; o[6] = b.z; o[7] = b.w; }
__device__ __forceinline__ float half_sum(float v) {
#pragma unroll
    for (int o = 1; o < 32; o <<= 1) v += __shfl_xor(v, o);
    return v;
}
__device__ __forceinline__ void p3_merge(Frame& F) {
    const int lane = F.lane, hl = lane >> 5, l32 = lane & 31;
    constexpr int NIT = M * 4;
    for (int it0 = 2 * F.gw; it0 < NIT; it0 += 2 * F.NGW) {
        v4u ov[2], gv[2], av[2], rv[2], pv[2]; int cc[2]; size_t mm[2];
#pragma unroll
        for (int u = 0; u < 2; ++u) {
            const int it = it0 + u, m = it >> 2, hp = it & 3, c = (2 * hp + hl) * DVH + 8 * l32; cc[u] = c; mm[u] = (size_t)m;
            const bf16* prow = F.PROJ + (size_t)m * NIN + c;
            ov[u] = __builtin_nontemporal_load((const v4u*)(F.OB + (size_t)m * D + c)); gv[u] = __builtin_nontemporal_load((const v4u*)(prow + C_GRET)); av[u] = __builtin_nontemporal_load((const v4u*)(prow + C_GA)); rv[u] = __builtin_nontemporal_load((const v4u*)(prow + C_GR)); pv[u] = __builtin_nontemporal_load((const v4u*)(F.AP + (size_t)m * D + c));
        }
#pragma unroll
        for (int u = 0; u < 2; ++u) {
            float o[8], g[8], ga[8], gr[8], ap[8], res[8];
            unpack8(ov[u], o); unpack8(gv[u], g); unpack8(av[u], ga); unpack8(rv[u], gr); unpack8(pv[u], ap);
            const f32x4 gn0 = *(const f32x4*)(F.gn_gain + cc[u]), gn1 = *(const f32x4*)(F.gn_gain + cc[u] + 4);
            const float gn[8] = {gn0.x, gn0.y, gn0.z, gn0.w, gn1.x, gn1.y, gn1.z, gn1.w};
            float sm = 0.f;
#pragma unroll
            for (int e = 0; e < 8; ++e) sm += o[e];
            const float mean = half_sum(sm) * (1.f / 256.f);
            float sq = 0.f;
#pragma unroll
            for (int e = 0; e < 8; ++e) { o[e] -= mean; sq += o[e] * o[e]; }
            const float rstd = 1.0f / sqrtf(half_sum(sq) * (1.f / 256.f) + EPS);
#pragma unroll
            for (int e = 0; e < 8; ++e) { const float r = g[e] * sigmoidf_(g[e]) * (o[e] * rstd * gn[e]); res[e] = sigmoidf_(ga[e]) * ap[e] + sigmoidf_(gr[e]) * r; }
            *(v4u*)(F.MM + mm[u] * D + cc[u]) = pack8(res);
        }
    }
    const int gt = blockIdx.x * 512 + F.tid, NT = F.G * 512;
    for (int gi = gt; gi < (4 + 128) * 15 * 128; gi += NT) {
        const int c8 = gi & 127, rr = gi >> 7, r = rr % 15, bb = rr / 15;
        float v8[8]; float* dst;
        if (bb < 4) { unpack8(*(const v4u*)(F.PROJ + (size_t)(bb * 2048 + 2033 + r) * NIN + C_POOL + 8 * c8), v8); dst = F.out + O_POOLP + ((size_t)bb * 15 + r) * 1024 + 8 * c8; }
        else { const int b = bb - 4, e = 8 + r; dst = F.out + O_POOLS + ((size_t)b * 15 + r) * 1024 + 8 * c8;
            if (e < 15) ld8f(F.state_pool + ((size_t)b * 15 + e) * 1024 + 8 * c8, v8); else unpack8(*(const v4u*)(F.PROJ + (size_t)(MP + b * 8 + e - 15) * NIN + C_POOL + 8 * c8), v8); }
        *(f32x4*)dst = (f32x4){v8[0], v8[1], v8[2], v8[3]}; *(f32x4*)(dst + 4) = (f32x4){v8[4], v8[5], v8[6], v8[7]};
    }
}

__device__ __forceinline__ float pair_sum(float s, LAS float* px, int w) {
    const float t = wave_sum(s);
    __syncthreads(); px[w] = t; __syncthreads();
    return t + px[w ^ 1];
}
template <bool HALF> __device__ __forceinline__ void p5_row(Frame& F, int m, int half) {
    constexpr int NJ = HALF ? 2 : 4; const int jb = HALF ? 2 * half : 0, lane = F.lane;
    LAS float* px = (LAS float*)F.lds;
    const v4u* mo = (const v4u*)(F.MOB + (size_t)m * D) + lane + 64 * jb; const f32x4* xr = (const f32x4*)xrow(F, m) + 2 * lane + 128 * jb;
    const f32x4* g1 = (const f32x4*)F.g_post_mix + 2 * lane + 128 * jb; const f32x4* g2 = (const f32x4*)F.g_pre_ffn + 2 * lane + 128 * jb;
    v4u mv[NJ]; f32x4 x[NJ][2]; float v[NJ][8]; float s = 0.f;
#pragma unroll
    for (int j = 0; j < NJ; ++j) { mv[j] = __builtin_nontemporal_load(mo + 64 * j); x[j][0] = __builtin_nontemporal_load(xr + 128 * j); x[j][1] = __builtin_nontemporal_load(xr + 128 * j + 1); }
#pragma unroll
    for (int j = 0; j < NJ; ++j) { unpack8(mv[j], v[j]);
#pragma unroll
        for (int e = 0; e < 8; ++e) s += v[j][e] * v[j][e]; }
    const float rs = 1.0f / sqrtf((HALF ? pair_sum(s, px, F.wave) : wave_sum(s)) * (1.f / D) + EPS);
    float s2 = 0.f; v4u* yo = (v4u*)(F.X1B + (size_t)m * D) + lane + 64 * jb;
#pragma unroll
    for (int j = 0; j < NJ; ++j) {
        const f32x4 ga = g1[128 * j], gb = g1[128 * j + 1];
        x[j][0] = x[j][0] + (f32x4){v[j][0], v[j][1], v[j][2], v[j][3]} * rs * ga; x[j][1] = x[j][1] + (f32x4){v[j][4], v[j][5], v[j][6], v[j][7]} * rs * gb;
        { v4u o; o.x = pk2(x[j][0].x, x[j][0].y); o.y = pk2(x[j][0].z, x[j][0].w); o.z = pk2(x[j][1].x, x[j][1].y); o.w = pk2(x[j][1].z, x[j][1].w); yo[64 * j] = o; }
        s2 += (x[j][0].x * x[j][0].x + x[j][0].y * x[j][0].y) + (x[j][0].z * x[j][0].z + x[j][0].w * x[j][0].w) + (x[j][1].x * x[j][1].x + x[j][1].y * x[j][1].y) + (x[j][1].z * x[j][1].z + x[j][1].w * x[j][1].w);
    }
    const float rs2 = 1.0f / sqrtf((HALF ? pair_sum(s2, px, F.wave) : wave_sum(s2)) * (1.f / D) + EPS);
    v4u* o8 = (v4u*)(F.XN + (size_t)m * D) + lane + 64 * jb;
#pragma unroll
    for (int j = 0; j < NJ; ++j) { const f32x4 ga = g2[128 * j], gb = g2[128 * j + 1]; const f32x4 a = x[j][0] * rs2 * ga, b2 = x[j][1] * rs2 * gb;
        v4u o; o.x = pk2(a.x, a.y); o.y = pk2(a.z, a.w); o.z = pk2(b2.x, b2.y); o.w = pk2(b2.z, b2.w); o8[64 * j] = o; }
}
__device__ __forceinline__ void p5_rows(Frame& F) {
    const int mfull = (M / F.NGW) * F.NGW;
    for (int m = F.gw; m < mfull; m += F.NGW) p5_row<false>(F, m, 0);
    for (int base = mfull + 4 * (int)blockIdx.x; base < M; base += 4 * F.G) { const int m = base + (F.wave >> 1); if (m < M) p5_row<true>(F, m, F.wave & 1); else { __syncthreads(); __syncthreads(); __syncthreads(); __syncthreads(); } }
}
template <bool HALF> __device__ __forceinline__ void p9_row(Frame& F, int m, int half, float* dst) {
    constexpr int NJ = HALF ? 2 : 4; const int jb = HALF ? 2 * half : 0, lane = F.lane;
    LAS float* px = (LAS float*)F.lds;
    const v4u* fo = (const v4u*)(F.MOB + (size_t)m * D) + lane + 64 * jb; const v4u* yi = (const v4u*)(F.X1B + (size_t)m * D) + lane + 64 * jb; f32x4* yo = (f32x4*)(dst + (size_t)m * D) + 2 * lane + 128 * jb;
    const f32x4* g1 = (const f32x4*)F.g_post_ffn + 2 * lane + 128 * jb;
    v4u mv[NJ]; f32x4 x[NJ][2]; float v[NJ][8]; float s = 0.f;
#pragma unroll
    for (int j = 0; j < NJ; ++j) { mv[j] = __builtin_nontemporal_load(fo + 64 * j); const v4u xb = __builtin_nontemporal_load(yi + 64 * j); x[j][0] = (f32x4){bflo(xb.x), bfhi(xb.x), bflo(xb.y), bfhi(xb.y)}; x[j][1] = (f32x4){bflo(xb.z), bfhi(xb.z), bflo(xb.w), bfhi(xb.w)}; }
#pragma unroll
    for (int j = 0; j < NJ; ++j) { unpack8(mv[j], v[j]);
#pragma unroll
        for (int e = 0; e < 8; ++e) s += v[j][e] * v[j][e]; }
    const float rs = 1.0f / sqrtf((HALF ? pair_sum(s, px, F.wave) : wave_sum(s)) * (1.f / D) + EPS);
#pragma unroll
    for (int j = 0; j < NJ; ++j) { const f32x4 ga = g1[128 * j], gb = g1[128 * j + 1];
        __builtin_nontemporal_store(x[j][0] + (f32x4){v[j][0], v[j][1], v[j][2], v[j][3]} * rs * ga, yo + 128 * j); __builtin_nontemporal_store(x[j][1] + (f32x4){v[j][4], v[j][5], v[j][6], v[j][7]} * rs * gb, yo + 128 * j + 1); }
}
__device__ __forceinline__ void p9_rows(Frame& F, float* dst) {
    const int mfull = (M / F.NGW) * F.NGW;
    for (int m = F.gw; m < mfull; m += F.NGW) p9_row<false>(F, m, 0, dst);
    for (int base = mfull + 4 * (int)blockIdx.x; base < M; base += 4 * F.G) { const int m = base + (F.wave >> 1); if (m < M) p9_row<true>(F, m, F.wave & 1, dst); else { __syncthreads(); __syncthreads(); } }
}

__device__ __forceinline__ float gelu_tanh(float g) {
    const float u = (g * g) * (1.5957691216057308f * 0.044715f * 1.4426950408889634f) + (1.5957691216057308f * 1.4426950408889634f);
    return g * __builtin_amdgcn_rcpf(1.0f + __builtin_amdgcn_exp2f(-(g * u)));
}
__device__ __forceinline__ void p7_conv(Frame& F) {
    constexpr int NCG = FF / 4, NRB = M / 8, NIT = NRB * NCG;
    const int gt = blockIdx.x * 512 + F.tid, NT = F.G * 512;
#pragma unroll 1
    for (int it = gt; it < NIT; it += NT) {
        const int rb = it / NCG, cg = it - rb * NCG, f0 = 4 * cg, m0 = rb * 8;
        const bool is_p = m0 < MP; const int t0 = is_p ? (m0 & 2047) : 0; const int sb = is_p ? 0 : (m0 - MP) >> 3;
        const bf16* ub = F.UP + (size_t)m0 * FF2 + f0;
        v2u av[10], ag[10];
#pragma unroll
        for (int r = 0; r < 10; ++r) { const int rr = (r < 2 && t0 == 0) ? 2 : r; av[r] = *(const v2u*)(ub + (size_t)(rr - 2) * FF2); ag[r] = *(const v2u*)(ub + (size_t)(rr - 2) * FF2 + FF); }
        f32x4 wv[3], wg[3];
#pragma unroll
        for (int j = 0; j < 3; ++j) { wv[j] = *(const f32x4*)(F.conv_w + (size_t)j * FF2 + f0); wg[j] = *(const f32x4*)(F.conv_w + (size_t)j * FF2 + FF + f0); }
        const f32x4 cbv = *(const f32x4*)(F.conv_b + f0), cbg = *(const f32x4*)(F.conv_b + FF + f0);
        f32x4 hv[3], hg[3];
#pragma unroll
        for (int r = 0; r < 2; ++r) {
            if (!is_p) { const float* sc = F.state_conv + ((size_t)sb * 2 + r) * FF2 + f0; hv[r + 1] = *(const f32x4*)sc; hg[r + 1] = *(const f32x4*)(sc + FF); }
            else if (t0 == 0) { hv[r + 1] = (f32x4){0.f, 0.f, 0.f, 0.f}; hg[r + 1] = hv[r + 1]; }
            else { hv[r + 1] = (f32x4){bflo(av[r].x), bfhi(av[r].x), bflo(av[r].y), bfhi(av[r].y)}; hg[r + 1] = (f32x4){bflo(ag[r].x), bfhi(ag[r].x), bflo(ag[r].y), bfhi(ag[r].y)}; }
        }
#pragma unroll
        for (int r = 0; r < 8; ++r) {
            const v2u rv = av[r + 2], rg = ag[r + 2];
            hv[0] = hv[1]; hv[1] = hv[2]; hg[0] = hg[1]; hg[1] = hg[2];
            hv[2] = (f32x4){bflo(rv.x), bfhi(rv.x), bflo(rv.y), bfhi(rv.y)}; hg[2] = (f32x4){bflo(rg.x), bfhi(rg.x), bflo(rg.y), bfhi(rg.y)};
            const f32x4 val = cbv + wv[0] * hv[0] + wv[1] * hv[1] + wv[2] * hv[2], gate = cbg + wg[0] * hg[0] + wg[1] * hg[1] + wg[2] * hg[2];
            f32x4 a; a.x = gelu_tanh(gate.x) * val.x; a.y = gelu_tanh(gate.y) * val.y; a.z = gelu_tanh(gate.z) * val.z; a.w = gelu_tanh(gate.w) * val.w;
            *(v2u*)(F.ACT + (size_t)(m0 + r) * FF + f0) = pack4(a);
            if (r >= 6) {
                float* o = nullptr;
                if (is_p) { if (t0 == 2040) o = F.out + O_CONVP + ((size_t)(m0 >> 11) * 2 + (r - 6)) * FF2; } else o = F.out + O_CONVS + ((size_t)sb * 2 + (r - 6)) * FF2;
                if (o) { *(f32x4*)(o + f0) = hv[2]; *(f32x4*)(o + FF + f0) = hg[2]; }
            }
        }
    }
}

struct Args { const float* in[18]; float* out; unsigned char* ws; int ph_lo, ph_hi, li, pad; };
template <int LO, int HI> __global__ void __launch_bounds__(NWAVES * 64, 2) skel_fwd(Args args) {
    extern __shared__ __attribute__((aligned(16))) unsigned char lds[];
    Frame F;
    F.lds = (LAS unsigned char*)lds;
    F.MISC = (volatile LAS unsigned*)(F.lds + LDSCTL_OFF);
    F.tid = threadIdx.x; F.lane = F.tid & 63; F.wave = __builtin_amdgcn_readfirstlane(F.tid >> 6);
    F.G = gridDim.x; F.gw = blockIdx.x * NWAVES + F.wave; F.NGW = F.G * NWAVES;
    unsigned char* ws = args.ws;
    F.ctl = (unsigned*)(ws + WS_CTL);
    F.xp = args.in[0]; F.xs = args.in[1]; F.state_pool = args.in[2]; F.state_ret = args.in[3]; F.state_conv = args.in[4]; F.g_pre_mix = args.in[5]; F.w_in = args.in[6]; F.w_pool = args.in[7];
    F.pool_scale = args.in[8]; F.gn_gain = args.in[9]; F.w_out = args.in[10]; F.g_post_mix = args.in[11]; F.g_pre_ffn = args.in[12]; F.w_up = args.in[13]; F.conv_w = args.in[14]; F.conv_b = args.in[15];
    F.w_down = args.in[16]; F.g_post_ffn = args.in[17]; F.out = args.out;
    F.WIN = (bf16*)(ws + WS_WIN); F.WUP = (bf16*)(ws + WS_WUP); F.WDN = (bf16*)(ws + WS_WDN); F.WOUT = (bf16*)(ws + WS_WOUT); F.WPOOL = (bf16*)(ws + WS_WPOOL);
    F.ROPE_C = (float*)(ws + WS_ROPE); F.ROPE_S = F.ROPE_C + 2056 * 64;
    F.XN = (bf16*)(ws + WS_XN); F.PROJ = (bf16*)(ws + WS_PROJ); F.UP = (bf16*)(ws + WS_PROJ); F.MOB = (bf16*)(ws + WS_PROJ);
    F.SP16 = (bf16*)(ws + WS_SP16); F.X1B = (bf16*)(ws + WS_X1);
    F.OB = (bf16*)(ws + WS_O); F.AP = (bf16*)(ws + WS_AP); F.MM = (bf16*)(ws + WS_MM); F.ACT = (bf16*)(ws + WS_O);
    for (int u = F.tid; u < (LDS_BYTES - LDSCTL_OFF) / 4; u += NWAVES * 64) ((LAS unsigned*)(F.lds + LDSCTL_OFF))[u] = 0u;
    __syncthreads();
    XcdBarrier bar; bar.bar = F.ctl + CW_BAR; bar.x = 0; bar.st = nullptr;
    if (N_LAUNCHES == 1) bar = xcd_barrier_post(F.ctl + CW_BAR, F.MISC + 8);
#define GRID_BAR() do { if (N_LAUNCHES == 1) xcd_barrier(bar); } while (0)
#define IN(k) (LO <= (k) && (k) < HI)
#define FRESH() do { int t_ = threadIdx.x; asm volatile("" : "+v"(t_)); F.tid = t_; F.lane = t_ & 63; } while (0)
#define SEAM(k) do { if constexpr (IN(k) && IN((k) + 1)) GRID_BAR(); } while (0)

#define REPS(k)
#define DUPBAR(k)
    const int rep = args.li;
    if constexpr (IN(0)) { FRESH(); REPS(0) { p0_prologue(F); DUPBAR(0); } SEAM(0); }
    if constexpr (IN(1)) {
      REPS(1) {
        pg8::Gemm g{F.XN, F.WIN, M, NIN, D}; pg8::HybridOrder S; S.init(M, NIN, D, F.G, (int)blockIdx.x, false);
        EpiProj E{F.PROJ, F.ROPE_C, F.ROPE_S}; pg8::SplitCtx X{(float*)(ws + WS_SLAB_A), F.ctl + CW_SPLIT};
        pg8::gemm_phase<EpiProj, pg8::HybridOrder, true, PG8_SP2, 5>(F.lds, g, S, E, X);
        if (rep == 0) { FRESH(); p0_deferred_weights(F, (LAS float*)(F.lds + F.wave * 16384)); }
        DUPBAR(1);
      }
        SEAM(1);
    }
    if constexpr (IN(2)) { FRESH(); REPS(2) { p2_mixers(F, rep); DUPBAR(2); } SEAM(2); }
    if constexpr (IN(3)) { FRESH(); REPS(3) { p3_merge(F); DUPBAR(3); } SEAM(3); }
    if constexpr (IN(4)) {
      REPS(4) {
        pg8::Gemm g{F.MM, F.WOUT, M, D, D}; pg8::HybridOrder S; S.init(M, D, D, F.G, (int)blockIdx.x);
        pg8::EpiBf16<0> E{F.MOB, D}; pg8::SplitCtx X{(float*)(ws + WS_SLAB_A), F.ctl + CW_SPLIT + 4096};
        pg8::gemm_phase<pg8::EpiBf16<0>, pg8::HybridOrder, true, PG8_SP2, 8>(F.lds, g, S, E, X);
        DUPBAR(4);
      }
        SEAM(4);
    }
    if constexpr (IN(5)) { FRESH(); REPS(5) { p5_rows(F); DUPBAR(5); } SEAM(5); }
    if constexpr (IN(6)) {
      REPS(6) {
        pg8::Gemm g{F.XN, F.WUP, M, FF2, D}; pg8::HybridOrder S; S.init(M, FF2, D, F.G, (int)blockIdx.x);
        pg8::EpiBf16<0> E{F.UP, FF2}; pg8::SplitCtx X{(float*)(ws + WS_SLAB_A), F.ctl + CW_SPLIT + 2 * 4096};
        pg8::gemm_phase<pg8::EpiBf16<0>, pg8::HybridOrder, true, PG8_SP2, 5>(F.lds, g, S, E, X);
        DUPBAR(6);
      }
        SEAM(6);
    }
    if constexpr (IN(7)) { FRESH(); REPS(7) { p7_conv(F); DUPBAR(7); } SEAM(7); }
    if constexpr (IN(8)) {
      REPS(8) {
        pg8::Gemm g{F.ACT, F.WDN, M, D, FF}; pg8::HybridOrder S; S.init(M, D, FF, F.G, (int)blockIdx.x);
        pg8::EpiBf16<0> E{F.MOB, D}; pg8::SplitCtx X{(float*)(ws + WS_SLAB_B), F.ctl + CW_SPLIT + 3 * 4096};
        pg8::gemm_phase<pg8::EpiBf16<0>, pg8::HybridOrder, true, PG8_SP2, 8>(F.lds, g, S, E, X);
        DUPBAR(8);
      }
        SEAM(8);
    }
    if constexpr (IN(9)) { FRESH(); p9_rows(F, (DUP_PHASE == 9 && rep == 1) ? (float*)(ws + WS_O) : F.out + O_Y); }
#undef IN
#undef SEAM
}


#if MK_N_LAUNCHES != 1
template <int P> static void launch_one(int grid, const Args& a, hipStream_t stream) { hipLaunchKernelGGL((skel_fwd<P, P + 1>), dim3(grid), dim3(NWAVES * 64), LDS_BYTES, stream, a); }
static void launch_phase(int li, int grid, const Args& a, hipStream_t stream) {
    switch (li) { case 0: launch_one<0>(grid, a, stream); break; case 1: launch_one<1>(grid, a, stream); break; case 2: launch_one<2>(grid, a, stream); break; case 3: launch_one<3>(grid, a, stream); break;
        case 4: launch_one<4>(grid, a, stream); break; case 5: launch_one<5>(grid, a, stream); break; case 6: launch_one<6>(grid, a, stream); break; case 7: launch_one<7>(grid, a, stream); break;
        case 8: launch_one<8>(grid, a, stream); break; default: launch_one<9>(grid, a, stream); break; }
}
#endif
static hipError_t set_lds_attr() {
    hipError_t e = hipSuccess;
#if MK_N_LAUNCHES == 1
    e = hipFuncSetAttribute((const void*)skel_fwd<0, N_PHASES>, hipFuncAttributeMaxDynamicSharedMemorySize, LDS_BYTES);
#else
#define SET1(P) if (e == hipSuccess) e = hipFuncSetAttribute((const void*)skel_fwd<P, P + 1>, hipFuncAttributeMaxDynamicSharedMemorySize, LDS_BYTES)
    SET1(0); SET1(1); SET1(2); SET1(3); SET1(4); SET1(5); SET1(6); SET1(7); SET1(8); SET1(9);
#undef SET1
#endif
    return e;
}
static hipError_t occ_query(int* per_cu) {
#if MK_N_LAUNCHES == 1
    return hipOccupancyMaxActiveBlocksPerMultiprocessor(per_cu, (const void*)skel_fwd<0, N_PHASES>, NWAVES * 64, LDS_BYTES);
#else
    return hipOccupancyMaxActiveBlocksPerMultiprocessor(per_cu, (const void*)skel_fwd<1, 2>, NWAVES * 64, LDS_BYTES);
#endif
}
extern "C" void kernel_launch(void* const* d_in, const int* in_sizes, int n_in, void* d_out, int out_size, void* d_ws, size_t ws_size, hipStream_t stream) {
    static int grid = 0;
    if (grid == 0) {
        if (n_in != 18 || (size_t)out_size != O_END || ws_size < WS_END) { fprintf(stderr, "kernel_launch: unexpected shapes: n_in %d out %d ws %zu (need %zu)\n", n_in, out_size, ws_size, (size_t)WS_END); grid = -1; return; }
        int dev = 0, cus = 0, per_cu = 0;
        if (hipGetDevice(&dev) != hipSuccess || hipDeviceGetAttribute(&cus, hipDeviceAttributeMultiprocessorCount, dev) != hipSuccess) { grid = -1; return; }
        if (set_lds_attr() != hipSuccess) { fprintf(stderr, "kernel_launch: hipFuncSetAttribute failed\n"); grid = -1; return; }
        if (occ_query(&per_cu) != hipSuccess || per_cu < 1) { fprintf(stderr, "kernel_launch: occupancy query says %d blocks per CU\n", per_cu); (void)hipGetLastError(); per_cu = 1; }
        grid = cus;
        fprintf(stderr, "kernel_launch: cus %d per_cu %d grid %d ws %zu\n", cus, per_cu, grid, ws_size);
    }
    if (grid < 0) return;
    (void)hipMemsetAsync((char*)d_ws + WS_CTL, 0, CTL_ZERO_BYTES, stream);
    Args a{};
    for (int i = 0; i < 18; ++i) a.in[i] = (const float*)d_in[i];
    a.out = (float*)d_out; a.ws = (unsigned char*)d_ws;
#if MK_N_LAUNCHES == 1
    {
        a.ph_lo = 0; a.ph_hi = N_PHASES; a.li = 0;
        void* kargs[] = {&a};
        hipError_t e = hipLaunchCooperativeKernel((const void*)skel_fwd<0, N_PHASES>, dim3(grid), dim3(NWAVES * 64), kargs, LDS_BYTES, stream);
        if (e != hipSuccess) fprintf(stderr, "kernel_launch: cooperative launch failed: %s (grid %d)\n", hipGetErrorString(e), grid);
    }
#else
    for (int li = 0; li < N_PHASES; ++li) { a.ph_lo = li; a.ph_hi = li + 1; a.li = 0; launch_phase(li, grid, a, stream); if (li == DUP_PHASE) { a.li = 1; launch_phase(li, grid, a, stream); if (li == 9) { a.li = 0; } } if (li == 2 && DUP_PHASE >= 20) { a.li = 1 + 16 * (DUP_PHASE - 20); launch_phase(li, grid, a, stream); } }
#endif
}
```

Measured before the change: 1.282 ms.

## Rework GEMM scheduling, transposes, barriers, conv phase and head-major Q/K/V layout

Bundles many changes. A new PartOrder scheduler for the input projection leaves some blocks idle so they can pack the pooling state. The weight transpose moves to 64x64 tiles with vector loads, and wave reductions use DPP instead of shuffles. Acquire fences in the barriers are replaced by a buffer invalidate, Q/K/V go to head-major scratch buffers in the projection epilogue, and the conv-FFN phase gains double-buffered loads and a vectorised GELU. The combined edits risk memory-ordering bugs from the dropped fences and workspace overlap from the new QH/KH/VH regions.

```diff
diff --git a/kernel.hip b/kernel.hip
--- a/kernel.hip
+++ b/kernel.hip
@@ -7,7 +7,7 @@
 typedef short bf16x8 __attribute__((ext_vector_type(8)));
 typedef float f32x4 __attribute__((ext_vector_type(4)));
 typedef unsigned u32x4 __attribute__((ext_vector_type(4)));
-constexpr int BM = 256, BK = 64, HALF = 128, HTB = HALF * BK * 2  , STAGE_BYTES = 8 * HTB, NXCD = 8, WGM = 2;
+constexpr int BM = 256, BK = 64, HALF = 128, HTB = HALF * BK * 2  , STAGE_BYTES = 8 * HTB, NXCD = 8, WGM = 4;
 
 __host__ __device__ __forceinline__ int lds_byte(int r, int c) { const int st = (r >> 4) * 2 + (c >> 5), rr = r & 15, cc = c & 31, ob = rr * 64 + cc * 2; return st * 1024 + (ob ^ (((ob >> 9) & 1) << 5)); }
 __host__ __device__ __forceinline__ void stage_rc(int b, int& R, int& C) { const int st = b / 1024, sb = b % 1024, swz = sb ^ (((sb >> 9) & 1) << 5); R = (st >> 1) * 16 + swz / 64; C = (st & 1) * 32 + (swz % 64) / 2; }
@@ -61,6 +61,26 @@
     __device__ __forceinline__ void a_ready(const Unit&) const {}
     __device__ __forceinline__ void done(const Unit&) const {}
 };
+struct PartOrder {
+    static constexpr int PWGM = 2;
+    int nM, nN, nwg, ntk, ng, base, size, j, nhelp, hrank;
+    __host__ __device__ void init(int M, int N, int K, int G, int c) {
+        nM = M / BM; nN = N / BM; nwg = nM * nN; ntk = K / BK;
+        const int R = (nwg + G - 1) / G, Gp = (nwg + R - 1) / R; nhelp = G - Gp;
+        const int NX = (G % NXCD) == 0 ? NXCD : 1, per = G / NX, x = c % NX; j = c / NX;
+        int b0 = 0; ng = 0;
+        for (int y = 0; y <= x; ++y) { const int nh = nhelp / NX + (y < nhelp % NX ? 1 : 0), g = per - nh; if (y < x) b0 += g * R; else ng = g; }
+        base = b0 < nwg ? b0 : nwg; const int e = b0 + ng * R; size = (e < nwg ? e : nwg) - base;
+        hrank = j >= ng ? (j - ng) * NX + x : -1;
+    }
+    __host__ __device__ bool next(int i, Unit& u) const {
+        const int local = i * ng + j; if (j >= ng || local >= size) return false;
+        const int wgid = base + local, nig = PWGM * nN, gid = wgid / nig, fm = gid * PWGM, gsz = (nM - fm) < PWGM ? (nM - fm) : PWGM;
+        u.pm = fm + ((wgid % nig) % gsz); u.pn = (wgid % nig) / gsz; u.k0 = 0; u.nt = ntk; u.np = 0; u.piece = 0; u.slot = 0; return true;
+    }
+    __device__ __forceinline__ void a_ready(const Unit&) const {}
+    __device__ __forceinline__ void done(const Unit&) const {}
+};
 struct SplitCtx { float* slabs; unsigned* cnt; };
 
 __device__ __forceinline__ unsigned cvt_pk_bf16(float lo, float hi) { unsigned r; asm volatile("v_cvt_pk_bf16_f32 %0, %1, %2" : "=v"(r) : "v"(lo), "v"(hi)); return r; }
@@ -126,8 +146,6 @@
         (void)__hip_atomic_fetch_add(cw, 1u, __ATOMIC_RELAXED, __HIP_MEMORY_SCOPE_AGENT);
         unsigned sp = 0;
         while (__hip_atomic_load(cw, __ATOMIC_RELAXED, __HIP_MEMORY_SCOPE_AGENT) < (unsigned)u.np) { __builtin_amdgcn_s_sleep(1); if (++sp > (1u << 24)) break; }
-        __builtin_amdgcn_fence(__ATOMIC_ACQUIRE, "agent");
-        asm volatile("s_waitcnt vmcnt(0)" ::: "memory");
     }
     asm volatile("" ::: "memory"); __builtin_amdgcn_s_barrier(); asm volatile("" ::: "memory");
     const int q0 = (16 * u.piece) / u.np, q1 = (16 * (u.piece + 1)) / u.np;
@@ -138,11 +156,11 @@
         if (u.np == NP) {
             u32x2 t0[NP], t1[NP];
 #pragma unroll
-            for (int pp = 0; pp < NP; ++pp) { t0[pp] = __builtin_amdgcn_raw_buffer_load_b64(rs, vo, pp * SLAB, 0); t1[pp] = __builtin_amdgcn_raw_buffer_load_b64(rs, vo, pp * SLAB + 4096, 0); }
+            for (int pp = 0; pp < NP; ++pp) { t0[pp] = __builtin_amdgcn_raw_buffer_load_b64(rs, vo, pp * SLAB, 16); t1[pp] = __builtin_amdgcn_raw_buffer_load_b64(rs, vo, pp * SLAB + 4096, 16); }
 #pragma unroll
             for (int pp = 0; pp < NP; ++pp) { v0 += bf4_to_f32(t0[pp]); v1 += bf4_to_f32(t1[pp]); }
         } else {
-            for (int pp = 0; pp < u.np; ++pp) { v0 += bf4_to_f32(__builtin_amdgcn_raw_buffer_load_b64(rs, vo, pp * SLAB, 0)); v1 += bf4_to_f32(__builtin_amdgcn_raw_buffer_load_b64(rs, vo, pp * SLAB + 4096, 0)); }
+            for (int pp = 0; pp < u.np; ++pp) { v0 += bf4_to_f32(__builtin_amdgcn_raw_buffer_load_b64(rs, vo, pp * SLAB, 16)); v1 += bf4_to_f32(__builtin_amdgcn_raw_buffer_load_b64(rs, vo, pp * SLAB + 4096, 16)); }
         }
         E.tri(v0, v1, u, q >> 3, (q >> 2) & 1, q & 3, wr, wc, fr, fq);
     }
@@ -301,6 +319,7 @@
 constexpr size_t WS_PROJ = 158 * MiB;
 constexpr size_t WS_O = 356 * MiB, WS_AP = 392 * MiB, WS_MM = 428 * MiB;
 constexpr size_t WS_SP16 = 464 * MiB;
+constexpr size_t WS_QH = 428 * MiB, WS_KH = 444 * MiB, WS_VH = 468 * MiB;
 constexpr size_t WS_X1 = 468 * MiB;
 constexpr size_t WS_END = 504 * MiB;
 constexpr int CW_TMO = 0, CW_CODE = 1, CW_Q2 = 64, CW_QW = 2048, CW_BAR = 4096, CW_SPLIT = 8192;
@@ -319,6 +338,7 @@
 #define RLX_AGENT __ATOMIC_RELAXED, __HIP_MEMORY_SCOPE_AGENT
 #define LDS_WAIT() asm volatile("s_waitcnt lgkmcnt(0)" ::: "memory")
 #define VM_WAIT() asm volatile("s_waitcnt vmcnt(0)" ::: "memory")
+#define LDS_BARRIER() asm volatile("s_waitcnt lgkmcnt(0)\n\ts_barrier" ::: "memory")
 __device__ __forceinline__ unsigned pk2(float lo, float hi) { return pg8::cvt_pk_bf16(lo, hi); }
 __device__ __forceinline__ float bflo(unsigned u) { return __uint_as_float(u << 16); }
 __device__ __forceinline__ float bfhi(unsigned u) { return __uint_as_float(u & 0xffff0000u); }
@@ -326,10 +346,11 @@
 __device__ __forceinline__ v4u pack8(const float (&f)[8]) { v4u o; o.x = pk2(f[0], f[1]); o.y = pk2(f[2], f[3]); o.z = pk2(f[4], f[5]); o.w = pk2(f[6], f[7]); return o; }
 __device__ __forceinline__ v2u pack4(f32x4 a) { v2u o; o.x = pk2(a[0], a[1]); o.y = pk2(a[2], a[3]); return o; }
 __device__ __forceinline__ float sigmoidf_(float x) { return __builtin_amdgcn_rcpf(1.0f + __expf(-x)); }
+template <int CTRL, int ROWMASK> __device__ __forceinline__ float dpp_f(float v) { return __builtin_bit_cast(float, __builtin_amdgcn_update_dpp(0, __builtin_bit_cast(int, v), CTRL, ROWMASK, 0xF, false)); }
+__device__ __forceinline__ float row_sum16(float v) { v += dpp_f<0xB1, 0xF>(v); v += dpp_f<0x4E, 0xF>(v); v += dpp_f<0x141, 0xF>(v); v += dpp_f<0x140, 0xF>(v); return v; }
 __device__ __forceinline__ float wave_sum(float v) {
-#pragma unroll
-    for (int o = 1; o < 64; o <<= 1) v += __shfl_xor(v, o);
-    return v;
+    v = row_sum16(v); v += dpp_f<0x142, 0xA>(v); v += dpp_f<0x143, 0xC>(v);
+    return __builtin_bit_cast(float, __builtin_amdgcn_readlane(__builtin_bit_cast(int, v), 63));
 }
 __device__ __forceinline__ bf16x8 as_bf16x8(v4u x) { return __builtin_bit_cast(bf16x8, x); }
 #define MFMA16(a, b, c) __builtin_amdgcn_mfma_f32_16x16x32_bf16((a), (b), (c), 0, 0, 0)
@@ -369,6 +390,7 @@
 __device__ __forceinline__ void xcd_barrier(const XcdBarrier& b) {
     asm volatile("s_waitcnt vmcnt(0)" ::: "memory");
     __syncthreads();
+    if (threadIdx.x == 64) asm volatile("buffer_inv sc1\n\ts_waitcnt vmcnt(0)" ::: "memory");
     if (threadIdx.x == 0) {
         unsigned* bar = b.bar;
         __builtin_amdgcn_s_waitcnt(0);
@@ -383,15 +405,14 @@
             const unsigned tg = og / nx;
             if (og + 1u == (tg + 1u) * nx) xb_add(&bar[XB_TOPGEN], 1u);
             else XB_SPIN(xb_ld(&bar[XB_TOPGEN]) == tg, bar);
-            __builtin_amdgcn_fence(__ATOMIC_ACQUIRE, "agent");
             xb_add(&bar[XB_XGEN(b.x)], 1u);
             asm volatile("s_waitcnt vmcnt(0)" ::: "memory");
         } else {
             XB_SPIN(xb_ld(&bar[XB_XGEN(b.x)]) == gen, bar);
-            __builtin_amdgcn_fence(__ATOMIC_ACQUIRE, "agent");
             asm volatile("s_waitcnt vmcnt(0)" ::: "memory");
         }
     }
+    asm volatile("" ::: "memory");
     __syncthreads();
 }
 
@@ -409,32 +430,37 @@
 __device__ __forceinline__ const float* xrow(const Frame& F, int m) { return m < MP ? F.xp + (size_t)m * D : F.xs + (size_t)(m - MP) * D; }
 
 __host__ __device__ __forceinline__ int unperm_d(int p) { const int g8 = p >> 3, e = p & 7; return e < 4 ? 4 * g8 + e : 64 + 4 * g8 + (e - 4); }
+constexpr int TSCR = 64 * 65 * 4;
 __device__ __forceinline__ void p0_transpose_item(const float* W, int K, int N, bf16* WT, LAS float* scr, int item, int lane, bool permqk = false) {
-    const int nblk = N / 32, kb = item / nblk, nb = item % nblk, k0 = 64 * kb, n0 = 32 * nb;
-    int src = n0 + (lane & 31); if (permqk && src >= C_Q && src < C_V) src = (src & ~127) + unperm_d(src & 127);
-#pragma unroll 8
-    for (int i = 0; i < 32; ++i) { const int kk = 2 * i + (lane >> 5); scr[kk * 33 + (lane & 31)] = __builtin_nontemporal_load(W + (size_t)(k0 + kk) * N + src); }
+    const int nblk = N / 64, kb = item / nblk, nb = item % nblk, k0 = 64 * kb, n0 = 64 * nb, r4 = lane >> 4, c4 = 4 * (lane & 15);
+    int src = n0 + c4; if (permqk && src >= C_Q && src < C_V) src = (src & ~127) + unperm_d(src & 127);
+    const float* wp = W + (size_t)(k0 + r4) * N + src;
+    f32x4 v[16];
+#pragma unroll
+    for (int i = 0; i < 16; ++i) v[i] = __builtin_nontemporal_load((const f32x4*)(wp + (size_t)(4 * i) * N));
+#pragma unroll
+    for (int i = 0; i < 16; ++i) { LAS float* d = scr + (4 * i + r4) * 65 + c4; d[0] = v[i].x; d[1] = v[i].y; d[2] = v[i].z; d[3] = v[i].w; }
     LDS_WAIT(); asm volatile("" ::: "memory");
     const int c = lane & 7;
 #pragma unroll
-    for (int j = 0; j < 4; ++j) { const int n = (lane >> 3) + 8 * j; const LAS float* s = scr + (8 * c) * 33 + n;
-        v4u o; o.x = pk2(s[0 * 33], s[1 * 33]); o.y = pk2(s[2 * 33], s[3 * 33]); o.z = pk2(s[4 * 33], s[5 * 33]); o.w = pk2(s[6 * 33], s[7 * 33]);
+    for (int j = 0; j < 8; ++j) { const int n = (lane >> 3) + 8 * j; const LAS float* s = scr + (8 * c) * 65 + n;
+        v4u o; o.x = pk2(s[0 * 65], s[1 * 65]); o.y = pk2(s[2 * 65], s[3 * 65]); o.z = pk2(s[4 * 65], s[5 * 65]); o.w = pk2(s[6 * 65], s[7 * 65]);
         *(v4u*)(WT + (size_t)(n0 + n) * K + k0 + 8 * c) = o; }
     LDS_WAIT(); asm volatile("" ::: "memory");
 }
-__device__ __forceinline__ void rms_row_to_bf16(const float* xr_, const float* g, bf16* orow, int lane) {
-    const f32x4* xr = (const f32x4*)xr_ + lane; const f32x4* gr = (const f32x4*)g + lane;
+__device__ __forceinline__ void rms_row_to_bf16(const float* xr_, const f32x4 (&G)[8], bf16* orow, int lane) {
+    const f32x4* xr = (const f32x4*)xr_ + lane;
     f32x4 v[8]; float s = 0.f;
 #pragma unroll
     for (int j = 0; j < 8; ++j) { v[j] = __builtin_nontemporal_load(xr + 64 * j); s += (v[j].x * v[j].x + v[j].y * v[j].y) + (v[j].z * v[j].z + v[j].w * v[j].w); }
     const float rs = 1.0f / sqrtf(wave_sum(s) * (1.f / D) + EPS);
     v2u* o8 = (v2u*)orow + lane;
 #pragma unroll
-    for (int j = 0; j < 8; ++j) { const f32x4 gg = gr[64 * j]; v2u o; o.x = pk2(v[j].x * rs * gg.x, v[j].y * rs * gg.y); o.y = pk2(v[j].z * rs * gg.z, v[j].w * rs * gg.w); o8[64 * j] = o; }
+    for (int j = 0; j < 8; ++j) { const f32x4 gg = G[j]; v2u o; o.x = pk2(v[j].x * rs * gg.x, v[j].y * rs * gg.y); o.y = pk2(v[j].z * rs * gg.z, v[j].w * rs * gg.w); o8[64 * j] = o; }
 }
 __device__ __forceinline__ void p0_deferred_weights(Frame& F, LAS float* scr) {
-    constexpr int I_UP = (D / 64) * (FF2 / 32), I_DN = (FF / 64) * (D / 32), I_OUT = (D / 64) * (D / 32), I_PL = (256 / 64) * (512 / 32);
-    constexpr int NITEMS = I_UP + I_DN + I_OUT + 4 * I_PL, CHUNK = 2, NQ = 16, PERQ = NITEMS / NQ;
+    constexpr int I_UP = (D / 64) * (FF2 / 64), I_DN = (FF / 64) * (D / 64), I_OUT = (D / 64) * (D / 64), I_PL = (256 / 64) * (512 / 64);
+    constexpr int NITEMS = I_UP + I_DN + I_OUT + 4 * I_PL, CHUNK = 1, NQ = 16, PERQ = NITEMS / NQ;
     static_assert(NITEMS % NQ == 0 && PERQ % CHUNK == 0, "deferred-weight queue split");
     const int qi = blockIdx.x & (NQ - 1);
     for (;;) {
@@ -454,11 +480,18 @@
     }
 }
 __device__ __forceinline__ void p0_prologue(Frame& F) {
-    LAS float* scr = (LAS float*)(F.lds + F.wave * 16384);
-    constexpr int I_IN = (D / 64) * (NIN / 32);
+    LAS float* scr = (LAS float*)(F.lds + F.wave * TSCR);
+    constexpr int I_IN = (D / 64) * (NIN / 64);
     for (int it = F.gw; it < I_IN; it += F.NGW) p0_transpose_item(F.w_in, D, NIN, F.WIN, scr, it, F.lane, true);
-    for (int m = F.NGW - 1 - F.gw; m < M; m += F.NGW) rms_row_to_bf16(xrow(F, m), F.g_pre_mix, F.XN + (size_t)m * D, F.lane);
-    for (int idx = blockIdx.x * 512 + F.tid; idx < 128 * 15 * 1024 / 4; idx += F.G * 512) { const f32x4 v = ((const f32x4*)F.state_pool)[idx]; ((v2u*)F.SP16)[idx] = pack4(v); }
+    {
+        f32x4 GP[8];
+#pragma unroll
+        for (int j = 0; j < 8; ++j) GP[j] = *((const f32x4*)F.g_pre_mix + F.lane + 64 * j);
+        const int mfull = (M / F.NGW) * F.NGW, rest = M - mfull, nhigh = I_IN % F.NGW, nlow = F.NGW - nhigh;
+        for (int m = F.gw; m < mfull; m += F.NGW) rms_row_to_bf16(xrow(F, m), GP, F.XN + (size_t)m * D, F.lane);
+        if (nhigh > 0 && rest % nlow == 0) { const int per = rest / nlow; if (F.gw >= nhigh) for (int q = 0; q < per; ++q) { const int m = mfull + (F.gw - nhigh) * per + q; rms_row_to_bf16(xrow(F, m), GP, F.XN + (size_t)m * D, F.lane); } }
+        else for (int m = mfull + F.NGW - 1 - F.gw; m < M; m += F.NGW) rms_row_to_bf16(xrow(F, m), GP, F.XN + (size_t)m * D, F.lane);
+    }
     for (int idx = blockIdx.x * 512 + F.tid; idx < 2056 * 64; idx += F.G * 512) {
         const int row = idx >> 6, i = idx & 63; const int pos = row < 2048 ? row : 16384 + (row - 2048);
         double th = 1.0; for (int k = 0; k < i; ++k) th *= 0.8659643233600653;
@@ -491,9 +524,43 @@
             v0 = y1; v1 = y2;
         }
         v4u w4; w4.x = pk2(v0[0], v0[1]); w4.y = pk2(v0[2], v0[3]); w4.z = pk2(v1[0], v1[1]); w4.w = pk2(v1[2], v1[3]);
-        *(v4u*)(O + (size_t)row * NIN + col) = w4;
+        bf16* dst = O + (size_t)row * NIN + col;
+        if (u.pm < MP / 256 && u.pn >= 4 && u.pn < 20) {
+            const int bb = row >> 11, t = row & 2047;
+            if (u.pn < 12) { const int hd = ((u.pn & 3) << 1) + bj; dst = (bf16*)((char*)O + ((u.pn < 8 ? WS_QH : WS_KH) - WS_PROJ)) + ((size_t)(bb * 8 + hd) * 2048 + t) * 128 + wc * 32 + 8 * fq; }
+            else { const int hd = u.pn - 12, sl = bj * 2 + (wc >> 1); dst = (bf16*)((char*)O + (WS_VH - WS_PROJ)) + ((size_t)((bb * 8 + hd) * NS + sl) * 2048 + t) * DVS + (wc & 1) * 32 + 8 * fq; }
+        }
+        *(v4u*)dst = w4;
+    }
+    __device__ __forceinline__ void qk_tile(const f32x4 (&acc)[2][2][4][2], const pg8::Unit& u, int wr, int wc, int fr, int fq) const {
+        const int g8 = 4 * wc + fq; const bool prompt = u.pm < MP / 256;
+        auto pos = [&](int step, int& row, int& prow, int& tl) __attribute__((always_inline)) {
+            row = u.pm * 256 + (step >> 2) * 128 + wr * 64 + (step & 3) * 16 + fr;
+            if (prompt) { const int t = row & 2047; prow = t; tl = t & 127; } else { tl = row & 7; prow = 2048 + tl; } };
+        f32x4 cc[2], ss[2];
+        { int row, prow, tl; pos(0, row, prow, tl); cc[0] = *(const f32x4*)(rc + prow * 64 + 4 * g8); ss[0] = *(const f32x4*)(rs + prow * 64 + 4 * g8); }
+        float lg2[2];
+#pragma unroll
+        for (int bj = 0; bj < 2; ++bj) lg2[bj] = __log2f(1.0f - __builtin_amdgcn_exp2f(-5.0f - (float)(((u.pn & 3) << 1) + bj)));
+#pragma unroll
+        for (int step = 0; step < 8; ++step) {
+            if (step + 1 < 8) { int row, prow, tl; pos(step + 1, row, prow, tl); cc[(step + 1) & 1] = *(const f32x4*)(rc + prow * 64 + 4 * g8); ss[(step + 1) & 1] = *(const f32x4*)(rs + prow * 64 + 4 * g8); }
+            int row, prow, tl; pos(step, row, prow, tl);
+            const f32x4 c = cc[step & 1], sn = ss[step & 1];
+#pragma unroll
+            for (int bj = 0; bj < 2; ++bj) {
+                const float sc = u.pn >= 8 ? KSCALE * __builtin_amdgcn_exp2f(-lg2[bj] * (float)tl) : __builtin_amdgcn_exp2f(lg2[bj] * (float)tl);
+                const f32x4 v0 = acc[step >> 2][bj][step & 3][0], v1 = acc[step >> 2][bj][step & 3][1];
+                const f32x4 y1 = (v0 * c - v1 * sn) * sc, y2 = (v1 * c + v0 * sn) * sc;
+                v4u w4; w4.x = pk2(y1[0], y1[1]); w4.y = pk2(y1[2], y1[3]); w4.z = pk2(y2[0], y2[1]); w4.w = pk2(y2[2], y2[3]);
+                bf16* dst = O + (size_t)row * NIN + u.pn * 256 + bj * 128 + wc * 32 + 8 * fq;
+                if (prompt) { const int bb = row >> 11, t = row & 2047, hd = ((u.pn & 3) << 1) + bj; dst = (bf16*)((char*)O + ((u.pn < 8 ? WS_QH : WS_KH) - WS_PROJ)) + ((size_t)(bb * 8 + hd) * 2048 + t) * 128 + wc * 32 + 8 * fq; }
+                *(v4u*)dst = w4;
+            }
+        }
     }
     __device__ __forceinline__ void operator()(const f32x4 (&acc)[2][2][4][2], const pg8::Unit& u, int wr, int wc, int fr, int fq) const {
+        if (u.pn >= 4 && u.pn < 12) { qk_tile(acc, u, wr, wc, fr, fq); return; }
 #pragma unroll
         for (int ai = 0; ai < 2; ++ai)
 #pragma unroll
@@ -524,21 +591,17 @@
 #pragma unroll
     for (int i = 0; i < 4; ++i) Racc[i] = (f32x4){0.f, 0.f, 0.f, 0.f};
     const int vt_r = w & 3, dg = w >> 2;
-    const bf16* pbase = F.PROJ + ((size_t)b * 2048) * NIN;
-    v4u sq[4], sk[4], sv[2];
-#define CH_ISSUE(c) do { const bf16* pr_ = pbase + (size_t)((c) * 128) * NIN; \
-        _Pragma("unroll") for (int i_ = 0; i_ < 4; ++i_) { const int ci = tid + 512 * i_, j = ci >> 4, ch = ci & 15; sq[i_] = *(const v4u*)(pr_ + (size_t)j * NIN + C_Q + h * 128 + 8 * ch); sk[i_] = *(const v4u*)(pr_ + (size_t)j * NIN + C_K + h * 128 + 8 * ch); } \
-        _Pragma("unroll") for (int i_ = 0; i_ < 2; ++i_) { const int ci = tid + 512 * i_, j = ci >> 3, ch = ci & 7; sv[i_] = *(const v4u*)(pr_ + (size_t)j * NIN + C_V + h * DVH + s * DVS + 8 * ch); } } while (0)
-#define CH_WRITE() do { \
+    const bf16* qh = (const bf16*)((const char*)F.PROJ + (WS_QH - WS_PROJ)) + (size_t)(b * 8 + h) * 2048 * 128; const bf16* kh = (const bf16*)((const char*)F.PROJ + (WS_KH - WS_PROJ)) + (size_t)(b * 8 + h) * 2048 * 128;
+    const bf16* vh = (const bf16*)((const char*)F.PROJ + (WS_VH - WS_PROJ)) + (size_t)((b * 8 + h) * NS + s) * 2048 * DVS;
+    v4u sqA[4], skA[4], svA[2], sqB[4], skB[4], svB[2];
+#define CH_ISSUE(c, sq, sk, sv) do { const int r0_ = (c) * 128; \
+        _Pragma("unroll") for (int i_ = 0; i_ < 4; ++i_) { const int ci = tid + 512 * i_; sq[i_] = *(const v4u*)(qh + (size_t)r0_ * 128 + 8 * ci); sk[i_] = *(const v4u*)(kh + (size_t)r0_ * 128 + 8 * ci); } \
+        _Pragma("unroll") for (int i_ = 0; i_ < 2; ++i_) { const int ci = tid + 512 * i_; sv[i_] = *(const v4u*)(vh + (size_t)r0_ * DVS + 8 * ci); } } while (0)
+#define CH_WRITE(sq, sk, sv) do { \
         _Pragma("unroll") for (int i_ = 0; i_ < 4; ++i_) { const int ci = tid + 512 * i_, j = ci >> 4, ch = ci & 15; *(LAS v4u*)(L + QI_OFF + (j * QI_LD + 8 * ch) * 2) = sq[i_]; *(LAS v4u*)(L + KI_OFF + (j * QI_LD + 8 * ch) * 2) = sk[i_]; } \
         _Pragma("unroll") for (int i_ = 0; i_ < 2; ++i_) { const int ci = tid + 512 * i_, j = ci >> 3, ch = ci & 7; *(LAS v4u*)(L + VI_OFF + (j * VI_LD + 8 * ch) * 2) = sv[i_]; } } while (0)
-    CH_ISSUE(0);
-#pragma unroll 1
-    for (int c = 0; c < 16; ++c) {
+    auto chunk = [&](const int c) __attribute__((always_inline)) {
         const size_t mrow0 = (size_t)b * 2048 + c * 128;
-        CH_WRITE();
-        __syncthreads();
-        if (c + 1 < 16) CH_ISSUE(c + 1);
         {
             bf16x8 afr[4];
 #pragma unroll
@@ -585,9 +648,16 @@
             }
             Racc[di] = acc * g127;
         }
-        __syncthreads();
+        LDS_BARRIER();
 #pragma unroll
         for (int di = 0; di < 4; ++di) { const int dt = dg * 4 + di; *(LAS v2u*)(L + RT_OFF + ((16 * vt_r + fr) * QI_LD + 16 * dt + 4 * fq) * 2) = pack4(Racc[di]); }
+    };
+    CH_ISSUE(0, sqA, skA, svA); CH_ISSUE(1, sqB, skB, svB);
+    LDS_BARRIER();
+#pragma unroll 1
+    for (int c = 0; c < 16; c += 2) {
+        CH_WRITE(sqA, skA, svA); LDS_BARRIER(); CH_ISSUE((c + 2 < 16 ? c + 2 : 15), sqA, skA, svA); chunk(c);
+        CH_WRITE(sqB, skB, svB); LDS_BARRIER(); CH_ISSUE((c + 3 < 16 ? c + 3 : 15), sqB, skB, svB); chunk(c + 1);
     }
 #undef CH_ISSUE
 #undef CH_WRITE
@@ -599,7 +669,7 @@
 }
 
 constexpr int SQ_OFF = 0, SKZ_OFF = 4096, SK_OFF = 8192, SV_OFF = 12288, SS_OFF = 20480, SRED_OFF = 24576;
-__device__ __forceinline__ void sample_unit(Frame& F, int unit) {
+__device__ __forceinline__ void sample_unit(Frame& F, int unit, unsigned* qctr, unsigned& nxt_) {
     const int h = unit & 7, b = unit >> 3;
     int tid_ = F.tid; asm volatile("" : "+v"(tid_));
     const int tid = tid_, lane = tid & 63, w = F.wave;
@@ -626,6 +696,7 @@
 #pragma unroll
         for (int e = 0; e < 8; ++e) vs[j * 256 + 8 * g + e] = f[e];
     }
+    if (tid == 0) nxt_ = __hip_atomic_fetch_add(qctr, 1u, RLX_AGENT);
     __syncthreads();
     {
         const int pr = tid >> 3, part = tid & 7, i = pr >> 3, j = pr & 7; float dot = 0.f;
@@ -702,20 +773,17 @@
         }
     }
 }
-__device__ __forceinline__ void pool_unit(Frame& F, int unit) {
+__device__ __forceinline__ void pool_unit(Frame& F, int unit, unsigned* qctr, unsigned& nxt_) {
     const int g = unit & 3, tile = unit >> 2, m0 = tile * 128;
     int tid_ = F.tid; asm volatile("" : "+v"(tid_));
     const int tid = tid_, lane = tid & 63, w = F.wave, fr = lane & 15, fq = lane >> 4;
     LAS unsigned char* L = F.lds;
-    bf16x8 bfr[4][8];
-    {
-        const bf16* wt = F.WPOOL + ((size_t)g * 512 + 64 * w + fr) * 256 + 8 * fq;
-#pragma unroll
-        for (int et = 0; et < 4; ++et)
-#pragma unroll
-            for (int kk = 0; kk < 8; ++kk) bfr[et][kk] = *(const bf16x8*)(wt + (size_t)(16 * et) * 256 + 32 * kk);
-    }
+    f32x4 sc[4]; bf16x8 bfr[4][8];
+#define POOL_WLOADS() do { _Pragma("unroll") for (int et = 0; et < 4; ++et) sc[et] = *(const f32x4*)(F.pool_scale + 512 * g + 64 * w + 16 * et + 4 * fq); \
+        const bf16* wt = F.WPOOL + ((size_t)g * 512 + 64 * w + fr) * 256 + 8 * fq; \
+        _Pragma("unroll") for (int et = 0; et < 4; ++et) _Pragma("unroll") for (int kk = 0; kk < 8; ++kk) bfr[et][kk] = *(const bf16x8*)(wt + (size_t)(16 * et) * 256 + 32 * kk); } while (0)
     if (m0 >= MP) {
+        POOL_WLOADS();
         if (g == 0) pool_z<2, 4>(F, g, m0, tid); else if (g == 1) pool_z<4, 4>(F, g, m0, tid); else if (g == 2) pool_z<8, 2>(F, g, m0, tid); else pool_z<16, 1>(F, g, m0, tid);
     } else {
         constexpr int UT_OFF = 128 * Z_LD * 2;
@@ -726,7 +794,8 @@
         for (int i = 0; i < 9; ++i) { const int ci = tid + 512 * i;
             if (ci < 143 * 32) { const int rw = ci >> 5, c8 = ci & 31; v4u v = (v4u){0u, 0u, 0u, 0u}; if (!(seq0 && rw < 15)) v = *(const v4u*)(src + (size_t)rw * NIN + 8 * c8);
                 *(LAS v4u*)(L + UT_OFF + (rw * Z_LD + 8 * c8) * 2) = v; } }
-        __syncthreads();
+        POOL_WLOADS();
+        LDS_BARRIER();
         const int W = 2 << g, c8 = tid & 31, j0 = (tid >> 5) * 8;
         const LAS unsigned char* up = L + UT_OFF + ((15 + j0) * Z_LD + 8 * c8) * 2;
         float sum[8], f[8], cur[8];
@@ -750,10 +819,8 @@
             for (int e = 0; e < 8; ++e) sum[e] -= f[e];
         }
     }
-    __syncthreads();
-    f32x4 sc[4];
-#pragma unroll
-    for (int et = 0; et < 4; ++et) sc[et] = *(const f32x4*)(F.pool_scale + 512 * g + 64 * w + 16 * et + 4 * fq);
+    if (tid == 0) nxt_ = __hip_atomic_fetch_add(qctr, 1u, RLX_AGENT);
+    LDS_BARRIER();
 #pragma unroll 1
     for (int rt = 0; rt < 8; ++rt) {
         bf16x8 afr[8];
@@ -782,22 +849,25 @@
         __syncthreads();
         const int u = (int)F.MISC[0] + (static_chain ? N_CHAIN : lo);
         if (u >= hi) break;
-        if (F.tid == 0) nxt_ = __hip_atomic_fetch_add(F.ctl + CW_Q2 + 64 * (rep & 15), 1u, RLX_AGENT);
-        if (u < N_CHAIN) chain_unit(F, u);
-        else if (u < N_CHAIN + N_POOLU) pool_unit(F, u - N_CHAIN);
-        else sample_unit(F, u - N_CHAIN - N_POOLU);
+        unsigned* qctr = F.ctl + CW_Q2 + 64 * (rep & 15);
+        if (u < N_CHAIN) { if (F.tid == 0) nxt_ = __hip_atomic_fetch_add(qctr, 1u, RLX_AGENT); chain_unit(F, u); }
+        else if (u < N_CHAIN + N_POOLU) pool_unit(F, u - N_CHAIN, qctr, nxt_);
+        else sample_unit(F, u - N_CHAIN - N_POOLU, qctr, nxt_);
     }
 }
 
 __device__ __forceinline__ void ld8f(const float* p, float (&o)[8]) { const f32x4 a = *(const f32x4*)p, b = *(const f32x4*)(p + 4); o[0] = a.x; o[1] = a.y; o[2] = a.z; o[3] = a.w; o[4] = b.x; o[5] = b.y; o[6] = b.z; o[7] = b.w; }
 __device__ __forceinline__ float half_sum(float v) {
-#pragma unroll
-    for (int o = 1; o < 32; o <<= 1) v += __shfl_xor(v, o);
-    return v;
+    v = row_sum16(v); v += dpp_f<0x142, 0xA>(v);
+    const float lo = __builtin_bit_cast(float, __builtin_amdgcn_readlane(__builtin_bit_cast(int, v), 31)), hi = __builtin_bit_cast(float, __builtin_amdgcn_readlane(__builtin_bit_cast(int, v), 63));
+    return (threadIdx.x & 32) ? hi : lo;
 }
 __device__ __forceinline__ void p3_merge(Frame& F) {
     const int lane = F.lane, hl = lane >> 5, l32 = lane & 31;
     constexpr int NIT = M * 4;
+    f32x4 GN[2][2]; const bool gn_fixed = ((2 * F.NGW) & 3) == 0;
+#pragma unroll
+    for (int u = 0; u < 2; ++u) { const int c0 = (2 * ((2 * F.gw + u) & 3) + hl) * DVH + 8 * l32; GN[u][0] = *(const f32x4*)(F.gn_gain + c0); GN[u][1] = *(const f32x4*)(F.gn_gain + c0 + 4); }
     for (int it0 = 2 * F.gw; it0 < NIT; it0 += 2 * F.NGW) {
         v4u ov[2], gv[2], av[2], rv[2], pv[2]; int cc[2]; size_t mm[2];
 #pragma unroll
@@ -810,7 +880,7 @@
         for (int u = 0; u < 2; ++u) {
             float o[8], g[8], ga[8], gr[8], ap[8], res[8];
             unpack8(ov[u], o); unpack8(gv[u], g); unpack8(av[u], ga); unpack8(rv[u], gr); unpack8(pv[u], ap);
-            const f32x4 gn0 = *(const f32x4*)(F.gn_gain + cc[u]), gn1 = *(const f32x4*)(F.gn_gain + cc[u] + 4);
+            f32x4 gn0 = GN[u][0], gn1 = GN[u][1]; if (!gn_fixed) { gn0 = *(const f32x4*)(F.gn_gain + cc[u]); gn1 = *(const f32x4*)(F.gn_gain + cc[u] + 4); }
             const float gn[8] = {gn0.x, gn0.y, gn0.z, gn0.w, gn1.x, gn1.y, gn1.z, gn1.w};
             float sm = 0.f;
 #pragma unroll
@@ -841,11 +911,14 @@
     __syncthreads(); px[w] = t; __syncthreads();
     return t + px[w ^ 1];
 }
-template <bool HALF> __device__ __forceinline__ void p5_row(Frame& F, int m, int half) {
+template <int NJ> __device__ __forceinline__ void load_gain(const float* g, int lane, int jb, f32x4 (&G)[NJ][2]) {
+#pragma unroll
+    for (int j = 0; j < NJ; ++j) { const f32x4* p = (const f32x4*)g + 2 * lane + 128 * (jb + j); G[j][0] = p[0]; G[j][1] = p[1]; }
+}
+template <bool HALF> __device__ __forceinline__ void p5_row(Frame& F, int m, int half, const f32x4 (&G1)[HALF ? 2 : 4][2], const f32x4 (&G2)[HALF ? 2 : 4][2]) {
     constexpr int NJ = HALF ? 2 : 4; const int jb = HALF ? 2 * half : 0, lane = F.lane;
     LAS float* px = (LAS float*)F.lds;
     const v4u* mo = (const v4u*)(F.MOB + (size_t)m * D) + lane + 64 * jb; const f32x4* xr = (const f32x4*)xrow(F, m) + 2 * lane + 128 * jb;
-    const f32x4* g1 = (const f32x4*)F.g_post_mix + 2 * lane + 128 * jb; const f32x4* g2 = (const f32x4*)F.g_pre_ffn + 2 * lane + 128 * jb;
     v4u mv[NJ]; f32x4 x[NJ][2]; float v[NJ][8]; float s = 0.f;
 #pragma unroll
     for (int j = 0; j < NJ; ++j) { mv[j] = __builtin_nontemporal_load(mo + 64 * j); x[j][0] = __builtin_nontemporal_load(xr + 128 * j); x[j][1] = __builtin_nontemporal_load(xr + 128 * j + 1); }
@@ -857,7 +930,7 @@
     float s2 = 0.f; v4u* yo = (v4u*)(F.X1B + (size_t)m * D) + lane + 64 * jb;
 #pragma unroll
     for (int j = 0; j < NJ; ++j) {
-        const f32x4 ga = g1[128 * j], gb = g1[128 * j + 1];
+        const f32x4 ga = G1[j][0], gb = G1[j][1];
         x[j][0] = x[j][0] + (f32x4){v[j][0], v[j][1], v[j][2], v[j][3]} * rs * ga; x[j][1] = x[j][1] + (f32x4){v[j][4], v[j][5], v[j][6], v[j][7]} * rs * gb;
         { v4u o; o.x = pk2(x[j][0].x, x[j][0].y); o.y = pk2(x[j][0].z, x[j][0].w); o.z = pk2(x[j][1].x, x[j][1].y); o.w = pk2(x[j][1].z, x[j][1].w); yo[64 * j] = o; }
         s2 += (x[j][0].x * x[j][0].x + x[j][0].y * x[j][0].y) + (x[j][0].z * x[j][0].z + x[j][0].w * x[j][0].w) + (x[j][1].x * x[j][1].x + x[j][1].y * x[j][1].y) + (x[j][1].z * x[j][1].z + x[j][1].w * x[j][1].w);
@@ -865,19 +938,21 @@
     const float rs2 = 1.0f / sqrtf((HALF ? pair_sum(s2, px, F.wave) : wave_sum(s2)) * (1.f / D) + EPS);
     v4u* o8 = (v4u*)(F.XN + (size_t)m * D) + lane + 64 * jb;
 #pragma unroll
-    for (int j = 0; j < NJ; ++j) { const f32x4 ga = g2[128 * j], gb = g2[128 * j + 1]; const f32x4 a = x[j][0] * rs2 * ga, b2 = x[j][1] * rs2 * gb;
+    for (int j = 0; j < NJ; ++j) { const f32x4 ga = G2[j][0], gb = G2[j][1]; const f32x4 a = x[j][0] * rs2 * ga, b2 = x[j][1] * rs2 * gb;
         v4u o; o.x = pk2(a.x, a.y); o.y = pk2(a.z, a.w); o.z = pk2(b2.x, b2.y); o.w = pk2(b2.z, b2.w); o8[64 * j] = o; }
 }
 __device__ __forceinline__ void p5_rows(Frame& F) {
     const int mfull = (M / F.NGW) * F.NGW;
-    for (int m = F.gw; m < mfull; m += F.NGW) p5_row<false>(F, m, 0);
-    for (int base = mfull + 4 * (int)blockIdx.x; base < M; base += 4 * F.G) { const int m = base + (F.wave >> 1); if (m < M) p5_row<true>(F, m, F.wave & 1); else { __syncthreads(); __syncthreads(); __syncthreads(); __syncthreads(); } }
-}
-template <bool HALF> __device__ __forceinline__ void p9_row(Frame& F, int m, int half, float* dst) {
+    { f32x4 G1[4][2], G2[4][2]; load_gain<4>(F.g_post_mix, F.lane, 0, G1); load_gain<4>(F.g_pre_ffn, F.lane, 0, G2);
+      for (int m = F.gw; m < mfull; m += F.NGW) p5_row<false>(F, m, 0, G1, G2); }
+    for (int base = mfull + 4 * (int)blockIdx.x; base < M; base += 4 * F.G) { const int m = base + (F.wave >> 1);
+        if (m < M) { f32x4 G1[2][2], G2[2][2]; load_gain<2>(F.g_post_mix, F.lane, 2 * (F.wave & 1), G1); load_gain<2>(F.g_pre_ffn, F.lane, 2 * (F.wave & 1), G2); p5_row<true>(F, m, F.wave & 1, G1, G2); }
+        else { __syncthreads(); __syncthreads(); __syncthreads(); __syncthreads(); } }
+}
+template <bool HALF> __device__ __forceinline__ void p9_row(Frame& F, int m, int half, float* dst, const f32x4 (&G1)[HALF ? 2 : 4][2]) {
     constexpr int NJ = HALF ? 2 : 4; const int jb = HALF ? 2 * half : 0, lane = F.lane;
     LAS float* px = (LAS float*)F.lds;
     const v4u* fo = (const v4u*)(F.MOB + (size_t)m * D) + lane + 64 * jb; const v4u* yi = (const v4u*)(F.X1B + (size_t)m * D) + lane + 64 * jb; f32x4* yo = (f32x4*)(dst + (size_t)m * D) + 2 * lane + 128 * jb;
-    const f32x4* g1 = (const f32x4*)F.g_post_ffn + 2 * lane + 128 * jb;
     v4u mv[NJ]; f32x4 x[NJ][2]; float v[NJ][8]; float s = 0.f;
 #pragma unroll
     for (int j = 0; j < NJ; ++j) { mv[j] = __builtin_nontemporal_load(fo + 64 * j); const v4u xb = __builtin_nontemporal_load(yi + 64 * j); x[j][0] = (f32x4){bflo(xb.x), bfhi(xb.x), bflo(xb.y), bfhi(xb.y)}; x[j][1] = (f32x4){bflo(xb.z), bfhi(xb.z), bflo(xb.w), bfhi(xb.w)}; }
@@ -887,54 +962,83 @@
         for (int e = 0; e < 8; ++e) s += v[j][e] * v[j][e]; }
     const float rs = 1.0f / sqrtf((HALF ? pair_sum(s, px, F.wave) : wave_sum(s)) * (1.f / D) + EPS);
 #pragma unroll
-    for (int j = 0; j < NJ; ++j) { const f32x4 ga = g1[128 * j], gb = g1[128 * j + 1];
+    for (int j = 0; j < NJ; ++j) { const f32x4 ga = G1[j][0], gb = G1[j][1];
         __builtin_nontemporal_store(x[j][0] + (f32x4){v[j][0], v[j][1], v[j][2], v[j][3]} * rs * ga, yo + 128 * j); __builtin_nontemporal_store(x[j][1] + (f32x4){v[j][4], v[j][5], v[j][6], v[j][7]} * rs * gb, yo + 128 * j + 1); }
 }
 __device__ __forceinline__ void p9_rows(Frame& F, float* dst) {
     const int mfull = (M / F.NGW) * F.NGW;
-    for (int m = F.gw; m < mfull; m += F.NGW) p9_row<false>(F, m, 0, dst);
-    for (int base = mfull + 4 * (int)blockIdx.x; base < M; base += 4 * F.G) { const int m = base + (F.wave >> 1); if (m < M) p9_row<true>(F, m, F.wave & 1, dst); else { __syncthreads(); __syncthreads(); } }
+    { f32x4 G1[4][2]; load_gain<4>(F.g_post_ffn, F.lane, 0, G1);
+      for (int m = F.gw; m < mfull; m += F.NGW) p9_row<false>(F, m, 0, dst, G1); }
+    for (int base = mfull + 4 * (int)blockIdx.x; base < M; base += 4 * F.G) { const int m = base + (F.wave >> 1);
+        if (m < M) { f32x4 G1[2][2]; load_gain<2>(F.g_post_ffn, F.lane, 2 * (F.wave & 1), G1); p9_row<true>(F, m, F.wave & 1, dst, G1); } else { __syncthreads(); __syncthreads(); } }
 }
 
 __device__ __forceinline__ float gelu_tanh(float g) {
     const float u = (g * g) * (1.5957691216057308f * 0.044715f * 1.4426950408889634f) + (1.5957691216057308f * 1.4426950408889634f);
     return g * __builtin_amdgcn_rcpf(1.0f + __builtin_amdgcn_exp2f(-(g * u)));
 }
+__device__ __forceinline__ f32x4 gelu_tanh4(f32x4 g) {
+    const f32x4 u = (g * g) * (1.5957691216057308f * 0.044715f * 1.4426950408889634f) + (1.5957691216057308f * 1.4426950408889634f);
+    const f32x4 t = g * u;
+    f32x4 e; e.x = __builtin_amdgcn_exp2f(-t.x); e.y = __builtin_amdgcn_exp2f(-t.y); e.z = __builtin_amdgcn_exp2f(-t.z); e.w = __builtin_amdgcn_exp2f(-t.w);
+    const f32x4 d = e + 1.0f;
+    f32x4 r; r.x = __builtin_amdgcn_rcpf(d.x); r.y = __builtin_amdgcn_rcpf(d.y); r.z = __builtin_amdgcn_rcpf(d.z); r.w = __builtin_amdgcn_rcpf(d.w);
+    return g * r;
+}
+__device__ __forceinline__ void p7_load(const Frame& F, int rb, int f0, v2u (&av)[10], v2u (&ag)[10], f32x4 (&sv)[2], f32x4 (&sg)[2]) {
+    const int m0 = rb * 8; const bool first = m0 < MP && (m0 & 2047) == 0;
+    const bf16* ub = F.UP + (size_t)m0 * FF2 + f0;
+#pragma unroll
+    for (int r = 0; r < 10; ++r) { const int rr = (r < 2 && first) ? 2 : r; av[r] = *(const v2u*)(ub + (size_t)(rr - 2) * FF2); ag[r] = *(const v2u*)(ub + (size_t)(rr - 2) * FF2 + FF); }
+    if (m0 >= MP) {
+        const float* sc = F.state_conv + (size_t)((m0 - MP) >> 3) * 2 * FF2 + f0;
+        sv[0] = *(const f32x4*)sc; sg[0] = *(const f32x4*)(sc + FF); sv[1] = *(const f32x4*)(sc + FF2); sg[1] = *(const f32x4*)(sc + FF2 + FF);
+    }
+}
 __device__ __forceinline__ void p7_conv(Frame& F) {
-    constexpr int NCG = FF / 4, NRB = M / 8, NIT = NRB * NCG;
-    const int gt = blockIdx.x * 512 + F.tid, NT = F.G * 512;
+    constexpr int NCG = FF / 4, NRB = M / 8;
+    const int gt = blockIdx.x * 512 + F.tid, NT = F.G * 512, NJ = NT / NCG, j = gt / NCG, cg = gt - j * NCG, f0 = 4 * cg;
+    if (j < NJ) {
+        f32x4 wv[3], wg[3];
+#pragma unroll
+        for (int q = 0; q < 3; ++q) { wv[q] = *(const f32x4*)(F.conv_w + (size_t)q * FF2 + f0); wg[q] = *(const f32x4*)(F.conv_w + (size_t)q * FF2 + FF + f0); }
+        const f32x4 cbv = *(const f32x4*)(F.conv_b + f0), cbg = *(const f32x4*)(F.conv_b + FF + f0);
+        v2u av[10], ag[10]; f32x4 sv[2], sg[2];
+        int rb = j;
+        p7_load(F, rb, f0, av, ag, sv, sg);
 #pragma unroll 1
-    for (int it = gt; it < NIT; it += NT) {
-        const int rb = it / NCG, cg = it - rb * NCG, f0 = 4 * cg, m0 = rb * 8;
-        const bool is_p = m0 < MP; const int t0 = is_p ? (m0 & 2047) : 0; const int sb = is_p ? 0 : (m0 - MP) >> 3;
-        const bf16* ub = F.UP + (size_t)m0 * FF2 + f0;
-        v2u av[10], ag[10];
-#pragma unroll
-        for (int r = 0; r < 10; ++r) { const int rr = (r < 2 && t0 == 0) ? 2 : r; av[r] = *(const v2u*)(ub + (size_t)(rr - 2) * FF2); ag[r] = *(const v2u*)(ub + (size_t)(rr - 2) * FF2 + FF); }
-        f32x4 wv[3], wg[3];
-#pragma unroll
-        for (int j = 0; j < 3; ++j) { wv[j] = *(const f32x4*)(F.conv_w + (size_t)j * FF2 + f0); wg[j] = *(const f32x4*)(F.conv_w + (size_t)j * FF2 + FF + f0); }
-        const f32x4 cbv = *(const f32x4*)(F.conv_b + f0), cbg = *(const f32x4*)(F.conv_b + FF + f0);
-        f32x4 hv[3], hg[3];
-#pragma unroll
-        for (int r = 0; r < 2; ++r) {
-            if (!is_p) { const float* sc = F.state_conv + ((size_t)sb * 2 + r) * FF2 + f0; hv[r + 1] = *(const f32x4*)sc; hg[r + 1] = *(const f32x4*)(sc + FF); }
-            else if (t0 == 0) { hv[r + 1] = (f32x4){0.f, 0.f, 0.f, 0.f}; hg[r + 1] = hv[r + 1]; }
-            else { hv[r + 1] = (f32x4){bflo(av[r].x), bfhi(av[r].x), bflo(av[r].y), bfhi(av[r].y)}; hg[r + 1] = (f32x4){bflo(ag[r].x), bfhi(ag[r].x), bflo(ag[r].y), bfhi(ag[r].y)}; }
-        }
-#pragma unroll
-        for (int r = 0; r < 8; ++r) {
-            const v2u rv = av[r + 2], rg = ag[r + 2];
-            hv[0] = hv[1]; hv[1] = hv[2]; hg[0] = hg[1]; hg[1] = hg[2];
-            hv[2] = (f32x4){bflo(rv.x), bfhi(rv.x), bflo(rv.y), bfhi(rv.y)}; hg[2] = (f32x4){bflo(rg.x), bfhi(rg.x), bflo(rg.y), bfhi(rg.y)};
-            const f32x4 val = cbv + wv[0] * hv[0] + wv[1] * hv[1] + wv[2] * hv[2], gate = cbg + wg[0] * hg[0] + wg[1] * hg[1] + wg[2] * hg[2];
-            f32x4 a; a.x = gelu_tanh(gate.x) * val.x; a.y = gelu_tanh(gate.y) * val.y; a.z = gelu_tanh(gate.z) * val.z; a.w = gelu_tanh(gate.w) * val.w;
-            *(v2u*)(F.ACT + (size_t)(m0 + r) * FF + f0) = pack4(a);
-            if (r >= 6) {
-                float* o = nullptr;
-                if (is_p) { if (t0 == 2040) o = F.out + O_CONVP + ((size_t)(m0 >> 11) * 2 + (r - 6)) * FF2; } else o = F.out + O_CONVS + ((size_t)sb * 2 + (r - 6)) * FF2;
-                if (o) { *(f32x4*)(o + f0) = hv[2]; *(f32x4*)(o + FF + f0) = hg[2]; }
+        while (rb < NRB) {
+            const int nrb = rb + NJ;
+            v2u nav[10], nag[10]; f32x4 nsv[2], nsg[2];
+            p7_load(F, nrb < NRB ? nrb : rb, f0, nav, nag, nsv, nsg);
+            const int m0 = rb * 8;
+            const bool is_p = m0 < MP; const int t0 = is_p ? (m0 & 2047) : 0; const int sb = is_p ? 0 : (m0 - MP) >> 3;
+            const bool zero = is_p && t0 == 0;
+            f32x4 hv[3], hg[3];
+#pragma unroll
+            for (int r = 0; r < 2; ++r) {
+                const f32x4 pv = (f32x4){bflo(av[r].x), bfhi(av[r].x), bflo(av[r].y), bfhi(av[r].y)}, pg = (f32x4){bflo(ag[r].x), bfhi(ag[r].x), bflo(ag[r].y), bfhi(ag[r].y)};
+#pragma unroll
+                for (int e = 0; e < 4; ++e) { hv[r + 1][e] = zero ? 0.f : (is_p ? pv[e] : sv[r][e]); hg[r + 1][e] = zero ? 0.f : (is_p ? pg[e] : sg[r][e]); }
             }
+#pragma unroll
+            for (int r = 0; r < 8; ++r) {
+                const v2u rv = av[r + 2], rg = ag[r + 2];
+                hv[0] = hv[1]; hv[1] = hv[2]; hg[0] = hg[1]; hg[1] = hg[2];
+                hv[2] = (f32x4){bflo(rv.x), bfhi(rv.x), bflo(rv.y), bfhi(rv.y)}; hg[2] = (f32x4){bflo(rg.x), bfhi(rg.x), bflo(rg.y), bfhi(rg.y)};
+                const f32x4 val = cbv + wv[0] * hv[0] + wv[1] * hv[1] + wv[2] * hv[2], gate = cbg + wg[0] * hg[0] + wg[1] * hg[1] + wg[2] * hg[2];
+                const f32x4 a = gelu_tanh4(gate) * val;
+                *(v2u*)(F.ACT + (size_t)(m0 + r) * FF + f0) = pack4(a);
+                if (r >= 6) {
+                    float* o = nullptr;
+                    if (is_p) { if (t0 == 2040) o = F.out + O_CONVP + ((size_t)(m0 >> 11) * 2 + (r - 6)) * FF2; } else o = F.out + O_CONVS + ((size_t)sb * 2 + (r - 6)) * FF2;
+                    if (o) { *(f32x4*)(o + f0) = hv[2]; *(f32x4*)(o + FF + f0) = hg[2]; }
+                }
+            }
+#pragma unroll
+            for (int r = 0; r < 10; ++r) { av[r] = nav[r]; ag[r] = nag[r]; }
+            sv[0] = nsv[0]; sv[1] = nsv[1]; sg[0] = nsg[0]; sg[1] = nsg[1];
+            rb = nrb;
         }
     }
 }
@@ -972,10 +1076,15 @@
     if constexpr (IN(0)) { FRESH(); REPS(0) { p0_prologue(F); DUPBAR(0); } SEAM(0); }
     if constexpr (IN(1)) {
       REPS(1) {
-        pg8::Gemm g{F.XN, F.WIN, M, NIN, D}; pg8::HybridOrder S; S.init(M, NIN, D, F.G, (int)blockIdx.x, false);
+        pg8::Gemm g{F.XN, F.WIN, M, NIN, D}; pg8::PartOrder S; S.init(M, NIN, D, F.G, (int)blockIdx.x);
         EpiProj E{F.PROJ, F.ROPE_C, F.ROPE_S}; pg8::SplitCtx X{(float*)(ws + WS_SLAB_A), F.ctl + CW_SPLIT};
-        pg8::gemm_phase<EpiProj, pg8::HybridOrder, true, PG8_SP2, 5>(F.lds, g, S, E, X);
-        if (rep == 0) { FRESH(); p0_deferred_weights(F, (LAS float*)(F.lds + F.wave * 16384)); }
+        pg8::gemm_phase<EpiProj, pg8::PartOrder, true, PG8_SP2, 5>(F.lds, g, S, E, X);
+        if (rep == 0) {
+            FRESH();
+            if (S.nhelp == 0 || S.hrank >= 0) { const int hb = S.nhelp == 0 ? (int)blockIdx.x : S.hrank, hn = S.nhelp == 0 ? F.G : S.nhelp;
+                for (int idx = hb * 512 + F.tid; idx < 128 * 15 * 1024 / 4; idx += hn * 512) { const f32x4 v = __builtin_nontemporal_load((const f32x4*)F.state_pool + idx); ((v2u*)F.SP16)[idx] = pack4(v); } }
+            p0_deferred_weights(F, (LAS float*)(F.lds + F.wave * TSCR));
+        }
         DUPBAR(1);
       }
         SEAM(1);
```

Result: faster. 1.216 ms (-5.1%).
